# Optimization experiments

Hardware: AMD Instinct MI355X
Metric: run time of the kernel (lower is better)

Reference implementation:

```python
"""Hybrid diffusion / flow-matching backbone: 2 post-norm (DeepNorm) layers over latent tokens with an
un-noised context prefix sharing the same weights.

Layer 0 (even): one combined input projection -> [Hyena order-2 bidirectional long convolution (512 ch) |
  windowed GQA with per-head sink and 2-D axial rotary (8 q heads, 2 kv heads)] -> concat -> one output proj.
Layer 1 (odd):  one combined input projection -> [bidirectional RWKV-7 time mixing (8 heads x 64) |
  bidirectional chunked gated DeltaNet (4 heads x 128)] -> concat -> one output proj.
Every layer: x <- LN(alpha*x + gate*mixer(mod(x))); x <- LN(alpha*x + gate*sqrelu_mlp(mod(x))).
adaLN shift/scale/gate come from SiLU(c) (latent) or SiLU(c_ctx) (context) through a per-layer linear map.

Inputs: x (BATCH, SEQ, D_MODEL), c (BATCH, D_MODEL), ctx (BATCH, CTX_LEN, D_MODEL), c_ctx (D_MODEL,), weights.
Output: latent stream (BATCH, SEQ, D_MODEL).
"""
import math
import jax, jax.numpy as jnp
from jax import lax

D_MODEL = 1024
BATCH = 32
SEQ = 2048
DEPTH = 2

GRID_W = 64
CTX_LEN = 256
MIX_W = D_MODEL
D_FF = 4 * D_MODEL
N_EVEN = (DEPTH + 1) // 2
N_ODD = DEPTH // 2
DEEPNORM_ALPHA = (2.0 * DEPTH) ** 0.25
DEEPNORM_BETA = (8.0 * DEPTH) ** -0.25
LN_EPS = 1e-5
N_MOD = 6

HY_W = MIX_W // 2
HY_SHORT = 3
HY_BANDS = 16
HY_PE_DIM = 2 * HY_BANDS + 1
HY_FFN = 64
HY_DECAY_MIN = -math.log(1e-2) / 1.5
HY_DECAY_MAX = -math.log(1e-2) / 0.3

HEAD_DIM = 64
SWA_HEADS = (MIX_W - HY_W) // HEAD_DIM
SWA_KV_HEADS = 2
SWA_GROUP = SWA_HEADS // SWA_KV_HEADS
WINDOW = 128
SWA_BLOCK = 128
ROPE_BASE = 10000.0

E_HY_COLS = 3 * HY_W
E_Q_COLS = SWA_HEADS * HEAD_DIM
E_KV_COLS = SWA_KV_HEADS * HEAD_DIM
E_IN_COLS = E_HY_COLS + E_Q_COLS + 2 * E_KV_COLS

RW_HEAD = 64
RW_W = MIX_W // 2
RW_HEADS = RW_W // RW_HEAD
RW_DECAY_LORA = 64
RW_AAA_LORA = 64
RW_GATE_LORA = 128
RW_GN_EPS = 64e-5
RW_COLS = 3 * RW_W + 2 * RW_DECAY_LORA + 2 * RW_AAA_LORA + RW_GATE_LORA

DN_HEAD = 128
DN_W = MIX_W - RW_W
DN_HEADS = DN_W // DN_HEAD
DN_SHORT = 3
DN_CHUNK = 64
DN_COLS = 4 * DN_W + 4 * DN_HEADS
O_IN_COLS = RW_COLS + DN_COLS


F32 = jnp.float32


def layer_norm(x, g, b):
    xf = x.astype(F32)
    mu = jnp.mean(xf, -1, keepdims=True)
    var = jnp.mean(jnp.square(xf - mu), -1, keepdims=True)
    return ((xf - mu) * lax.rsqrt(var + LN_EPS) * g + b).astype(x.dtype)


def l2_normalize(t, eps=1e-6):
    tf = t.astype(F32)
    return tf * lax.rsqrt(jnp.sum(tf * tf, -1, keepdims=True) + eps)


def centred_conv(u, w):
    """Depthwise centred convolution along tokens with zero padding. u (B,L,C), w (K,C), K odd."""
    width = w.shape[0]
    pad = width // 2
    L = u.shape[1]
    up = jnp.pad(u, ((0, 0), (pad, pad), (0, 0)))
    out = up[:, 0:L] * w[0]
    for j in range(1, width):
        out = out + up[:, j:j + L] * w[j]
    return out


def sq_relu_mlp(h, w1, w2):
    return jnp.square(jax.nn.relu(h @ w1)) @ w2


def hyena_filters(L, w1, b1, w2, b2, freq, w3, decay):
    """Implicit filters for a sequence of length L: FFN(sinusoidal pos features) * exp-decay window.
    Returns forward (offsets 0..L-1) and backward (offsets -0..-(L-1)) filters, each (L, HY_W)."""
    t = jnp.arange(L, dtype=F32)
    t_norm = t / max(L - 1, 1)
    bands = jnp.linspace(1e-4, HY_BANDS - 1, HY_BANDS, dtype=F32)
    ang = 2.0 * math.pi * t[:, None] * bands[None, :] / L
    pe = jnp.concatenate([t_norm[:, None], jnp.cos(ang), -jnp.sin(ang)], axis=-1)
    h = jnp.sin(freq * (pe @ w1 + b1))
    h = jnp.sin(freq * (h @ w2 + b2))
    h = (h @ w3) * jnp.exp(-t_norm[:, None] * jnp.abs(decay))
    return h[:, :HY_W], h[:, HY_W:]


def bidir_long_conv(u, h_fwd, h_bwd, bias):
    """y[t] = sum_{s<=t} h_fwd[t-s] u[s] + sum_{s>t} h_bwd[s-t] u[s] + bias*u[t], via one size-2L FFT."""
    L = u.shape[1]
    k = jnp.concatenate([h_fwd, jnp.zeros_like(h_fwd[:1]), h_bwd[:0:-1]], axis=0)
    uf = jnp.fft.rfft(u.astype(F32), n=2 * L, axis=1)
    kf = jnp.fft.rfft(k.astype(F32), n=2 * L, axis=0)
    y = jnp.fft.irfft(uf * kf[None], n=2 * L, axis=1)[:, :L]
    return (y + u.astype(F32) * bias).astype(u.dtype)


def hyena_mixer(p, conv_w, w1, b1, w2, b2, freq, w3, decay, bias):
    """p (B,L,3*HY_W) projected columns -> (B,L,HY_W): x0 * (h conv (x1 * v))."""
    z = centred_conv(p, conv_w)
    x0, x1, v = jnp.split(z, 3, axis=-1)
    h_f, h_b = hyena_filters(p.shape[1], w1, b1, w2, b2, freq, w3, decay)
    return x0 * bidir_long_conv(x1 * v, h_f, h_b, bias)


def axial_rope(t):
    """t (B,L,H,HEAD_DIM): first half of dims rotated by grid row, second half by grid column."""
    L = t.shape[1]
    pos = jnp.arange(L, dtype=jnp.int32)
    half = HEAD_DIM // 2
    quarter = half // 2
    inv_freq = ROPE_BASE ** (-jnp.arange(quarter, dtype=F32) / quarter)
    tf = t.astype(F32)

    def rot(u, p):
        ang = p.astype(F32)[:, None] * inv_freq[None, :]
        cos = jnp.cos(ang)[None, :, None, :]
        sin = jnp.sin(ang)[None, :, None, :]
        u1, u2 = u[..., :quarter], u[..., quarter:]
        return jnp.concatenate([u1 * cos - u2 * sin, u1 * sin + u2 * cos], axis=-1)

    out = jnp.concatenate([rot(tf[..., :half], pos // GRID_W), rot(tf[..., half:], pos % GRID_W)], axis=-1)
    return out.astype(t.dtype)


def sink_softmax(s, sink):
    """s (B,HKV,G,Q,K) float32 logits; sink (HKV,G): softmax over keys plus one value-less sink logit."""
    sk = sink.astype(F32)[None, :, :, None, None]
    m = jnp.maximum(jnp.max(s, -1, keepdims=True), sk)
    p = jnp.exp(s - m)
    return p / (jnp.sum(p, -1, keepdims=True) + jnp.exp(sk - m))


def windowed_attention_latent(q, k, v, kc, vc, sink):
    """q (B,L,HKV,G,d) ; k,v (B,L,HKV,d) ; kc,vc (B,CTX,HKV,d).
    Each latent query reads latent keys with |i-j| <= WINDOW plus all context keys in one softmax."""
    bsz, L = q.shape[0], q.shape[1]
    n_blk = L // SWA_BLOCK
    span = SWA_BLOCK + 2 * WINDOW
    scale = HEAD_DIM ** -0.5
    kp = jnp.pad(k, ((0, 0), (WINDOW, WINDOW), (0, 0), (0, 0)))
    vp = jnp.pad(v, ((0, 0), (WINDOW, WINDOW), (0, 0), (0, 0)))

    def one_block(b):
        start = b * SWA_BLOCK
        qb = lax.dynamic_slice_in_dim(q, start, SWA_BLOCK, axis=1)
        kb = lax.dynamic_slice_in_dim(kp, start, span, axis=1)
        vb = lax.dynamic_slice_in_dim(vp, start, span, axis=1)
        qpos = start + jnp.arange(SWA_BLOCK)
        kpos = start - WINDOW + jnp.arange(span)
        ok = (jnp.abs(qpos[:, None] - kpos[None, :]) <= WINDOW) & (kpos[None, :] >= 0) & (kpos[None, :] < L)
        s_loc = jnp.einsum('bqhgd,bkhd->bhgqk', qb, kb).astype(F32) * scale
        s_loc = jnp.where(ok, s_loc, -jnp.inf)
        s_ctx = jnp.einsum('bqhgd,bchd->bhgqc', qb, kc).astype(F32) * scale
        p = sink_softmax(jnp.concatenate([s_loc, s_ctx], axis=-1), sink).astype(v.dtype)
        return (jnp.einsum('bhgqk,bkhd->bqhgd', p[..., :span], vb)
                + jnp.einsum('bhgqc,bchd->bqhgd', p[..., span:], vc))

    o = lax.map(one_block, jnp.arange(n_blk))
    return jnp.moveaxis(o, 0, 1).reshape(bsz, L, SWA_HEADS * HEAD_DIM)


def context_attention(qc, kc, vc, sink):
    """Context queries attend to all context keys (no window, no position) plus the sink."""
    bsz, Lc = qc.shape[0], qc.shape[1]
    s = jnp.einsum('bqhgd,bchd->bhgqc', qc, kc).astype(F32) * (HEAD_DIM ** -0.5)
    p = sink_softmax(s, sink).astype(vc.dtype)
    return jnp.einsum('bhgqc,bchd->bqhgd', p, vc).reshape(bsz, Lc, SWA_HEADS * HEAD_DIM)


def split_swa(p):
    bsz, L = p.shape[0], p.shape[1]
    o1 = E_HY_COLS
    o2 = o1 + E_Q_COLS
    o3 = o2 + E_KV_COLS
    q = p[..., o1:o2].reshape(bsz, L, SWA_HEADS, HEAD_DIM)
    k = p[..., o2:o3].reshape(bsz, L, SWA_KV_HEADS, HEAD_DIM)
    v = p[..., o3:].reshape(bsz, L, SWA_KV_HEADS, HEAD_DIM)
    return q, k, v


def even_mixer(h_lat, h_ctx, w_in, w_out, hy_conv, hy_w1, hy_b1, hy_w2, hy_b2, hy_freq, hy_w3,
               hy_decay, hy_bias, sink, ctx_out):
    bsz, L = h_lat.shape[0], h_lat.shape[1]
    Lc = h_ctx.shape[1]
    p_lat = h_lat @ w_in
    p_ctx = h_ctx @ w_in
    sink_g = sink.reshape(SWA_KV_HEADS, SWA_GROUP)
    q, k, v = split_swa(p_lat)
    qc, kc, vc = split_swa(p_ctx)
    q = axial_rope(q).reshape(bsz, L, SWA_KV_HEADS, SWA_GROUP, HEAD_DIM)
    k = axial_rope(k)
    y_a = hyena_mixer(p_lat[..., :E_HY_COLS], hy_conv, hy_w1, hy_b1, hy_w2, hy_b2, hy_freq, hy_w3,
                      hy_decay, hy_bias)
    y_b = windowed_attention_latent(q, k, v, kc, vc, sink_g)
    y_lat = jnp.concatenate([y_a, y_b], axis=-1) @ w_out
    if not ctx_out:
        return y_lat, None
    yc_a = hyena_mixer(p_ctx[..., :E_HY_COLS], hy_conv, hy_w1, hy_b1, hy_w2, hy_b2, hy_freq, hy_w3,
                       hy_decay, hy_bias)
    yc_b = context_attention(qc.reshape(bsz, Lc, SWA_KV_HEADS, SWA_GROUP, HEAD_DIM), kc, vc, sink_g)
    y_ctx = jnp.concatenate([yc_a, yc_b], axis=-1) @ w_out
    return y_lat, y_ctx


def _heads(t):
    return t.astype(F32).reshape(t.shape[0], t.shape[1], RW_HEADS, RW_HEAD)


def rwkv7_features(p, mu, w0, w2, a0, a2, g2, k_k, k_a):
    """p (B,L,RW_COLS). Centred token shift, then r,k,v, per-direction decay / in-context rate, gate."""
    bsz, L = p.shape[0], p.shape[1]
    pp = jnp.pad(p, ((0, 0), (1, 1), (0, 0)))
    p = p + mu * (0.5 * (pp[:, :-2] + pp[:, 2:]) - p)
    o1, o2, o3 = RW_W, 2 * RW_W, 3 * RW_W
    o4 = o3 + 2 * RW_DECAY_LORA
    o5 = o4 + 2 * RW_AAA_LORA
    r, k, v = p[..., :o1], p[..., o1:o2], p[..., o2:o3]
    wd = p[..., o3:o4].reshape(bsz, L, 2, RW_DECAY_LORA)
    ad = p[..., o4:o5].reshape(bsz, L, 2, RW_AAA_LORA)
    gd = p[..., o5:]
    w_log = -jax.nn.softplus(-(w0 + jnp.einsum('bldr,drc->bldc', jnp.tanh(wd), w2))) - 0.5
    decay = jnp.exp(-jnp.exp(w_log.astype(F32)))
    a = jax.nn.sigmoid(a0 + jnp.einsum('bldr,drc->bldc', ad, a2))
    g = jax.nn.sigmoid(gd) @ g2
    kk = l2_normalize((k * k_k).reshape(bsz, L, RW_HEADS, RW_HEAD)).reshape(bsz, L, RW_W)
    k_dir = k[:, :, None] * (1.0 + (a - 1.0) * k_a)
    b_dir = kk[:, :, None] * a
    return r, v, g, kk, decay, k_dir, b_dir


def rwkv7_scan(r, decay, k, v, kk, b, s0, reverse):
    """S_t = S_{t-1} (diag(w_t) - kk_t^T b_t) + v_t^T k_t ; y_t = S_t r_t. Inputs (B,L,H,N), s0 (B,H,Nv,Nk)."""
    def step(S, inp):
        r_t, w_t, k_t, v_t, kk_t, b_t = inp
        sa = jnp.einsum('bhvk,bhk->bhv', S, kk_t)
        S = S * w_t[:, :, None, :] - sa[..., None] * b_t[:, :, None, :] + v_t[..., None] * k_t[:, :, None, :]
        return S, jnp.einsum('bhvk,bhk->bhv', S, r_t)

    xs = tuple(jnp.moveaxis(t, 1, 0) for t in (r, decay, k, v, kk, b))
    S, ys = lax.scan(step, s0, xs, reverse=reverse)
    return jnp.moveaxis(ys, 0, 1), S


def rwkv7_direction(f_lat, f_ctx, d, s0, r_k):
    """One direction: context scan from zero, latent scan from the final context state."""
    reverse = d == 1

    def run(f, s_init):
        r, v, g, kk, decay, k_dir, b_dir = f
        rh, vh, kh = _heads(r), _heads(v), _heads(k_dir[:, :, d])
        y, s = rwkv7_scan(rh, _heads(decay[:, :, d]), kh, vh, _heads(kk), _heads(b_dir[:, :, d]), s_init, reverse)
        bonus = jnp.sum(rh * kh * r_k, -1, keepdims=True) * vh
        return y, bonus, s

    yc, bc, s_ctx = run(f_ctx, s0)
    yl, bl, _ = run(f_lat, s_ctx)
    return yl, bl, yc, bc


def rwkv7_output(y, bonus, g, gn_g, gn_b):
    bsz, L = y.shape[0], y.shape[1]
    mu = jnp.mean(y, -1, keepdims=True)
    var = jnp.mean(jnp.square(y - mu), -1, keepdims=True)
    yn = ((y - mu) * lax.rsqrt(var + RW_GN_EPS)).reshape(bsz, L, RW_W) * gn_g + gn_b
    return ((yn + bonus.reshape(bsz, L, RW_W)) * g).astype(g.dtype)


def rwkv7_mixer(p_lat, p_ctx, mu, w0, w2, a0, a2, g2, k_k, k_a, r_k, gn_g, gn_b, ctx_out):
    f_lat = rwkv7_features(p_lat, mu, w0, w2, a0, a2, g2, k_k, k_a)
    f_ctx = rwkv7_features(p_ctx, mu, w0, w2, a0, a2, g2, k_k, k_a)
    s_zero = jnp.zeros((p_lat.shape[0], RW_HEADS, RW_HEAD, RW_HEAD), F32)
    yl_f, bl_f, yc_f, bc_f = rwkv7_direction(f_lat, f_ctx, 0, s_zero, r_k)
    yl_b, bl_b, yc_b, bc_b = rwkv7_direction(f_lat, f_ctx, 1, s_zero, r_k)
    y_lat = rwkv7_output(yl_f + yl_b, bl_f + bl_b, f_lat[2], gn_g, gn_b)
    y_ctx = rwkv7_output(yc_f + yc_b, bc_f + bc_b, f_ctx[2], gn_g, gn_b) if ctx_out else None
    return y_lat, y_ctx


def gdn_features(p, conv_w, A_log, dt_bias):
    """p (B,L,DN_COLS) -> q,k (l2-normed, B,L,H,dk), v (B,L,H,dv), z gate, log-decay and beta (B,L,2,H)."""
    bsz, L = p.shape[0], p.shape[1]
    qkv = jax.nn.silu(centred_conv(p[..., :3 * DN_W], conv_w))
    q, k, v = jnp.split(qkv, 3, axis=-1)
    q = l2_normalize(q.reshape(bsz, L, DN_HEADS, DN_HEAD)) * (DN_HEAD ** -0.5)
    k = l2_normalize(k.reshape(bsz, L, DN_HEADS, DN_HEAD))
    v = v.reshape(bsz, L, DN_HEADS, DN_HEAD).astype(F32)
    z = p[..., 3 * DN_W:4 * DN_W]
    gates = p[..., 4 * DN_W:].astype(F32).reshape(bsz, L, 2, 2, DN_HEADS)
    g_log = -jnp.exp(A_log) * jax.nn.softplus(gates[:, :, 0] + dt_bias)
    beta = jax.nn.sigmoid(gates[:, :, 1])
    return q, k, v, z, g_log, beta


def gdn_chunked(q, k, v, g_log, beta, s0):
    """Gated delta rule S_t = a_t (I - b_t k_t k_t^T) S_{t-1} + b_t k_t v_t^T, o_t = S_t^T q_t,
    evaluated chunk-wise (WY form). q,k (B,L,H,dk) ; v (B,L,H,dv) ; g_log,beta (B,L,H) ; s0 (B,H,dk,dv)."""
    bsz, L = q.shape[0], q.shape[1]
    C = DN_CHUNK
    n = L // C

    def chunks(t):
        return jnp.moveaxis(t.reshape(bsz, n, C, *t.shape[2:]), 2, 3)

    qc, kc, vc = chunks(q), chunks(k), chunks(v)
    G = jnp.cumsum(chunks(g_log), axis=-1)
    bc = chunks(beta)
    causal = jnp.tril(jnp.ones((C, C), bool))
    strict = jnp.tril(jnp.ones((C, C), bool), -1)
    diff = G[..., :, None] - G[..., None, :]
    decay_mat = jnp.where(causal, jnp.exp(jnp.where(causal, diff, 0.0)), 0.0)
    A = jnp.where(strict, bc[..., :, None] * jnp.einsum('bnhid,bnhjd->bnhij', kc, kc) * decay_mat, 0.0)
    T = A + jnp.eye(C, dtype=F32)
    u0 = lax.linalg.triangular_solve(T, bc[..., None] * vc, left_side=True, lower=True, unit_diagonal=True)
    w = lax.linalg.triangular_solve(T, (bc * jnp.exp(G))[..., None] * kc, left_side=True, lower=True,
                                    unit_diagonal=True)
    qk = jnp.einsum('bnhid,bnhjd->bnhij', qc, kc) * decay_mat
    q_dec = qc * jnp.exp(G)[..., None]
    k_dec = kc * jnp.exp(G[..., -1:] - G)[..., None]
    g_end = jnp.exp(G[..., -1])

    def step(S, inp):
        u0_c, w_c, qk_c, q_c, k_c, ge = inp
        u = u0_c - jnp.einsum('bhck,bhkv->bhcv', w_c, S)
        o = jnp.einsum('bhck,bhkv->bhcv', q_c, S) + jnp.einsum('bhij,bhjv->bhiv', qk_c, u)
        S = ge[..., None, None] * S + jnp.einsum('bhck,bhcv->bhkv', k_c, u)
        return S, o

    xs = tuple(jnp.moveaxis(t, 1, 0) for t in (u0, w, qk, q_dec, k_dec, g_end))
    S, o = lax.scan(step, s0, xs)
    o = jnp.moveaxis(jnp.moveaxis(o, 0, 1), 2, 3).reshape(bsz, L, DN_HEADS, DN_HEAD)
    return o, S


def gdn_run(f, d, s0):
    q, k, v, z, g_log, beta = f
    g_d, b_d = g_log[:, :, d], beta[:, :, d]
    if d == 0:
        return gdn_chunked(q, k, v, g_d, b_d, s0)
    flip = lambda t: jnp.flip(t, axis=1)
    o, S = gdn_chunked(flip(q), flip(k), flip(v), flip(g_d), flip(b_d), s0)
    return flip(o), S


def gdn_output(o, z, norm_g):
    bsz, L = o.shape[0], o.shape[1]
    on = o * lax.rsqrt(jnp.mean(o * o, -1, keepdims=True) + 1e-6) * norm_g
    return (on.reshape(bsz, L, DN_W) * jax.nn.silu(z.astype(F32))).astype(z.dtype)


def gdn_mixer(p_lat, p_ctx, conv_w, A_log, dt_bias, norm_g, ctx_out):
    f_lat = gdn_features(p_lat, conv_w, A_log, dt_bias)
    f_ctx = gdn_features(p_ctx, conv_w, A_log, dt_bias)
    s_zero = jnp.zeros((p_lat.shape[0], DN_HEADS, DN_HEAD, DN_HEAD), F32)
    oc_f, sc_f = gdn_run(f_ctx, 0, s_zero)
    ol_f, _ = gdn_run(f_lat, 0, sc_f)
    oc_b, sc_b = gdn_run(f_ctx, 1, s_zero)
    ol_b, _ = gdn_run(f_lat, 1, sc_b)
    y_lat = gdn_output(ol_f + ol_b, f_lat[3], norm_g)
    y_ctx = gdn_output(oc_f + oc_b, f_ctx[3], norm_g) if ctx_out else None
    return y_lat, y_ctx


def odd_mixer(h_lat, h_ctx, w_in, w_out, rw_mu, rw_w0, rw_w2, rw_a0, rw_a2, rw_g2, rw_kk, rw_ka, rw_rk,
              rw_lnx_g, rw_lnx_b, dn_conv, dn_A_log, dn_dt_bias, dn_norm_g, ctx_out):
    p_lat = h_lat @ w_in
    p_ctx = h_ctx @ w_in
    yc_l, yc_c = rwkv7_mixer(p_lat[..., :RW_COLS], p_ctx[..., :RW_COLS], rw_mu, rw_w0, rw_w2, rw_a0, rw_a2,
                             rw_g2, rw_kk, rw_ka, rw_rk, rw_lnx_g, rw_lnx_b, ctx_out)
    yd_l, yd_c = gdn_mixer(p_lat[..., RW_COLS:], p_ctx[..., RW_COLS:], dn_conv, dn_A_log, dn_dt_bias,
                           dn_norm_g, ctx_out)
    y_lat = jnp.concatenate([yc_l, yd_l], axis=-1) @ w_out
    y_ctx = jnp.concatenate([yc_c, yd_c], axis=-1) @ w_out if ctx_out else None
    return y_lat, y_ctx


def setup_inputs(seed: int = 0) -> dict:
    key = jax.random.key(seed)
    keys = iter(jax.random.split(key, 64))

    def normal(shape, std):
        return std * jax.random.normal(next(keys), shape, F32)

    def uniform(shape, lo, hi):
        return jax.random.uniform(next(keys), shape, F32, lo, hi)

    dt = jnp.exp(uniform((N_ODD, 2, DN_HEADS), math.log(1e-3), math.log(1e-1)))
    return {
        "x": normal((BATCH, SEQ, D_MODEL), 1.0),
        "c": normal((BATCH, D_MODEL), 1.0),
        "ctx": normal((BATCH, CTX_LEN, D_MODEL), 1.0),
        "c_ctx": normal((D_MODEL,), 1.0),
        "mod_w": normal((DEPTH, D_MODEL, N_MOD * D_MODEL), 0.5 * D_MODEL ** -0.5),
        "mod_b": normal((DEPTH, N_MOD * D_MODEL), 0.02),
        "ln_g": 1.0 + normal((DEPTH, 2, D_MODEL), 0.02),
        "ln_b": normal((DEPTH, 2, D_MODEL), 0.02),
        "mlp_w1": normal((DEPTH, D_MODEL, D_FF), D_MODEL ** -0.5),
        "mlp_w2": normal((DEPTH, D_FF, D_MODEL), DEEPNORM_BETA * D_FF ** -0.5),
        "e_w_in": normal((N_EVEN, D_MODEL, E_IN_COLS), D_MODEL ** -0.5),
        "e_w_out": normal((N_EVEN, MIX_W, D_MODEL), DEEPNORM_BETA * MIX_W ** -0.5),
        "hy_conv": normal((N_EVEN, HY_SHORT, E_HY_COLS), HY_SHORT ** -0.5),
        "hy_ffn_w1": normal((N_EVEN, HY_PE_DIM, HY_FFN), HY_PE_DIM ** -0.5),
        "hy_ffn_b1": normal((N_EVEN, HY_FFN), 0.1),
        "hy_ffn_w2": normal((N_EVEN, HY_FFN, HY_FFN), HY_FFN ** -0.5),
        "hy_ffn_b2": normal((N_EVEN, HY_FFN), 0.1),
        "hy_sin_freq": 1.0 + normal((N_EVEN, HY_FFN), 0.1),
        "hy_ffn_w3": normal((N_EVEN, HY_FFN, 2 * HY_W), HY_FFN ** -0.5),
        "hy_decay": jnp.linspace(HY_DECAY_MIN, HY_DECAY_MAX, 2 * HY_W, dtype=F32)
                    * (1.0 + normal((N_EVEN, 2 * HY_W), 0.05)),
        "hy_bias": normal((N_EVEN, HY_W), 1.0),
        "attn_sink": normal((N_EVEN, SWA_HEADS), 0.5),
        "o_w_in": normal((N_ODD, D_MODEL, O_IN_COLS), D_MODEL ** -0.5),
        "o_w_out": normal((N_ODD, MIX_W, D_MODEL), DEEPNORM_BETA * MIX_W ** -0.5),
        "rw_mu": 0.5 + normal((N_ODD, RW_COLS), 0.1),
        "rw_w0": jnp.linspace(-6.0, -1.0, RW_W, dtype=F32) + normal((N_ODD, 2, RW_W), 0.1),
        "rw_w2": normal((N_ODD, 2, RW_DECAY_LORA, RW_W), 0.5 * RW_DECAY_LORA ** -0.5),
        "rw_a0": normal((N_ODD, 2, RW_W), 0.1),
        "rw_a2": normal((N_ODD, 2, RW_AAA_LORA, RW_W), 0.5 * RW_AAA_LORA ** -0.5),
        "rw_g2": normal((N_ODD, RW_GATE_LORA, RW_W), RW_GATE_LORA ** -0.5),
        "rw_kk": 0.85 + normal((N_ODD, RW_W), 0.05),
        "rw_ka": 1.0 + normal((N_ODD, RW_W), 0.05),
        "rw_rk": normal((N_ODD, RW_HEADS, RW_HEAD), 0.1),
        "rw_lnx_g": 1.0 + normal((N_ODD, RW_W), 0.02),
        "rw_lnx_b": normal((N_ODD, RW_W), 0.02),
        "dn_conv": normal((N_ODD, DN_SHORT, 3 * DN_W), DN_SHORT ** -0.5),
        "dn_A_log": jnp.log(uniform((N_ODD, 2, DN_HEADS), 1.0, 16.0)),
        "dn_dt_bias": dt + jnp.log(-jnp.expm1(-dt)),
        "dn_norm_g": 1.0 + normal((N_ODD, DN_HEAD), 0.02),
    }


def reference(x, c, ctx, c_ctx, mod_w, mod_b, ln_g, ln_b, mlp_w1, mlp_w2, e_w_in, e_w_out, hy_conv,
              hy_ffn_w1, hy_ffn_b1, hy_ffn_w2, hy_ffn_b2, hy_sin_freq, hy_ffn_w3, hy_decay, hy_bias, attn_sink,
              o_w_in, o_w_out, rw_mu, rw_w0, rw_w2, rw_a0, rw_a2, rw_g2, rw_kk, rw_ka, rw_rk, rw_lnx_g,
              rw_lnx_b, dn_conv, dn_A_log, dn_dt_bias, dn_norm_g):
    alpha = DEEPNORM_ALPHA
    for i in range(DEPTH):
        ctx_out = i != DEPTH - 1
        m_lat = jax.nn.silu(c) @ mod_w[i] + mod_b[i]
        m_ctx = jax.nn.silu(c_ctx) @ mod_w[i] + mod_b[i]
        sh1, sc1, g1, sh2, sc2, g2 = jnp.split(m_lat[:, None, :], N_MOD, axis=-1)
        csh1, csc1, cg1, csh2, csc2, cg2 = jnp.split(m_ctx, N_MOD, axis=-1)
        h_lat = x * (1.0 + sc1) + sh1
        h_ctx = ctx * (1.0 + csc1) + csh1
        j = i // 2
        if i % 2 == 0:
            y_lat, y_ctx = even_mixer(h_lat, h_ctx, e_w_in[j], e_w_out[j], hy_conv[j], hy_ffn_w1[j], hy_ffn_b1[j],
                                      hy_ffn_w2[j], hy_ffn_b2[j], hy_sin_freq[j], hy_ffn_w3[j], hy_decay[j],
                                      hy_bias[j], attn_sink[j], ctx_out)
        else:
            y_lat, y_ctx = odd_mixer(h_lat, h_ctx, o_w_in[j], o_w_out[j], rw_mu[j], rw_w0[j], rw_w2[j], rw_a0[j],
                                     rw_a2[j], rw_g2[j], rw_kk[j], rw_ka[j], rw_rk[j], rw_lnx_g[j], rw_lnx_b[j],
                                     dn_conv[j], dn_A_log[j], dn_dt_bias[j], dn_norm_g[j], ctx_out)
        x = layer_norm(alpha * x + g1 * y_lat, ln_g[i, 0], ln_b[i, 0])
        x = layer_norm(alpha * x + g2 * sq_relu_mlp(x * (1.0 + sc2) + sh2, mlp_w1[i], mlp_w2[i]),
                       ln_g[i, 1], ln_b[i, 1])
        if ctx_out:
            ctx = layer_norm(alpha * ctx + cg1 * y_ctx, ln_g[i, 0], ln_b[i, 0])
            ctx = layer_norm(alpha * ctx + cg2 * sq_relu_mlp(ctx * (1.0 + csc2) + csh2, mlp_w1[i], mlp_w2[i]),
                             ln_g[i, 1], ln_b[i, 1])
    return x
```

## Files before the change

kernel.hip:

```cpp
#include <hip/hip_runtime.h>
#include <hip/hip_cooperative_groups.h>
#include <cstdio>
#include <cstdint>
namespace cg = cooperative_groups;

typedef unsigned short u16;
typedef __attribute__((ext_vector_type(8))) short bf16x8;
typedef __attribute__((ext_vector_type(4))) float f32x4;
typedef __attribute__((ext_vector_type(16))) float f32x16;

#define DEV __device__ __forceinline__

constexpr int NLAT = 65536, NCTX = 8192, NTOK = 73728;
constexpr int PS0 = 2304;
constexpr int PS1 = 4096;
constexpr int DNO = 1920;
constexpr float ALPHA = 1.4142135623730951f;

constexpr size_t OFF_WIN0 = 0;
constexpr size_t OFF_WOUT0 = OFF_WIN0 + (size_t)2304 * 1024 * 2;
constexpr size_t OFF_W1_0 = OFF_WOUT0 + (size_t)1024 * 1024 * 2;
constexpr size_t OFF_W1_1 = OFF_W1_0 + (size_t)4096 * 1024 * 2;
constexpr size_t OFF_W2_0 = OFF_W1_1 + (size_t)4096 * 1024 * 2;
constexpr size_t OFF_W2_1 = OFF_W2_0 + (size_t)4096 * 1024 * 2;
constexpr size_t OFF_WIN1 = OFF_W2_1 + (size_t)4096 * 1024 * 2;
constexpr size_t OFF_WOUT1 = OFF_WIN1 + (size_t)4096 * 1024 * 2;
constexpr size_t OFF_MODV = OFF_WOUT1 + (size_t)1024 * 1024 * 2;
constexpr size_t OFF_KR2048 = OFF_MODV + (size_t)2 * 33 * 6144 * 4;
constexpr size_t OFF_KR256 = OFF_KR2048 + (size_t)512 * 4096 * 2;
constexpr size_t OFF_ROPE = OFF_KR256 + (size_t)512 * 512 * 2;
constexpr size_t OFF_BSUM = OFF_ROPE + 8192;
constexpr size_t OFF_G2T = OFF_BSUM + (size_t)65536 * 16 * 4;
constexpr size_t OFF_BAR = OFF_G2T + (size_t)512 * 128 * 2;
constexpr size_t OFF_X = (size_t)64 << 20;
constexpr size_t OFF_HY = OFF_X + (size_t)NTOK * 1024 * 2;
constexpr size_t OFF_BIG = OFF_HY + (size_t)NTOK * 1024 * 2;
constexpr size_t WS_NEED = OFF_BIG + (size_t)NTOK * 4096 * 2;
static_assert(OFF_BAR + 16384 <= OFF_X, "ws map");
constexpr size_t SO_U = 0;
constexpr size_t SO_X0 = SO_U + (size_t)512 * 32 * 2048 * 2;
constexpr size_t SO_UC = SO_X0 + (size_t)512 * 32 * 2048 * 2;
constexpr size_t SO_X0C = SO_UC + (size_t)512 * 32 * 256 * 2;

struct Params {
  const float *x, *c, *ctx, *c_ctx, *mod_w, *mod_b, *ln_g, *ln_b, *mlp_w1, *mlp_w2, *e_w_in, *e_w_out, *hy_conv,
      *hy_w1, *hy_b1, *hy_w2, *hy_b2, *hy_freq, *hy_w3, *hy_decay, *hy_bias, *attn_sink, *o_w_in, *o_w_out,
      *rw_mu, *rw_w0, *rw_w2, *rw_a0, *rw_a2, *rw_g2, *rw_kk, *rw_ka, *rw_rk, *rw_lnx_g, *rw_lnx_b,
      *dn_conv, *dn_A_log, *dn_dt_bias, *dn_norm_g;
  float* out;
  char* ws;
};

DEV u16 f2bf(float f) { unsigned u = __float_as_uint(f); u += 0x7fffu + ((u >> 16) & 1u); return (u16)(u >> 16); }
DEV float bf2f(u16 h) { return __uint_as_float(((unsigned)h) << 16); }
DEV float bflo(unsigned u) { return __uint_as_float(u << 16); }
DEV float bfhi(unsigned u) { return __uint_as_float(u & 0xffff0000u); }
DEV unsigned pack2(float a, float b) { return (unsigned)f2bf(a) | ((unsigned)f2bf(b) << 16); }
DEV void unpack8(const uint4& v, float* f) {
  f[0] = bflo(v.x); f[1] = bfhi(v.x); f[2] = bflo(v.y); f[3] = bfhi(v.y);
  f[4] = bflo(v.z); f[5] = bfhi(v.z); f[6] = bflo(v.w); f[7] = bfhi(v.w);
}
DEV uint4 pack8(const float* f) {
  uint4 v; v.x = pack2(f[0], f[1]); v.y = pack2(f[2], f[3]); v.z = pack2(f[4], f[5]); v.w = pack2(f[6], f[7]); return v;
}
DEV int modrow(int r) { return r < NLAT ? (r >> 11) : 32; }
DEV float sigm(float x) { return 1.f / (1.f + __expf(-x)); }
DEV float silu(float x) { return x / (1.f + __expf(-x)); }
DEV float softplus(float x) { return fmaxf(x, 0.f) + __logf(1.f + __expf(-fabsf(x))); }
DEV float fast_tanh(float x) { return 1.f - 2.f / (1.f + __expf(2.f * x)); }
DEV float wave_sum(float v) {
#pragma unroll
  for (int o = 32; o > 0; o >>= 1) v += __shfl_xor(v, o, 64);
  return v;
}

DEV void transpose_tile(const float* __restrict__ src, int K, int N, int Npad, u16* __restrict__ dst, int tile,
                               u16* sm) {
  const int tid = threadIdx.x;
  const int ntn = Npad >> 6;
  const int tk = tile / ntn, tn = tile - tk * ntn;
  const int n = tid & 63, kq = tid >> 6;
  const int gn = tn * 64 + n;
#pragma unroll 4
  for (int i = 0; i < 16; ++i) {
    int k = kq + 4 * i;
    float v = (gn < N) ? src[(size_t)(tk * 64 + k) * N + gn] : 0.f;
    sm[n * 66 + k] = f2bf(v);
  }
  __syncthreads();
  const int n2 = tid >> 2, q = tid & 3;
  const unsigned* s32 = (const unsigned*)sm + (n2 * 66 + q * 16) / 2;
  uint4 a, b;
  a.x = s32[0]; a.y = s32[1]; a.z = s32[2]; a.w = s32[3];
  b.x = s32[4]; b.y = s32[5]; b.z = s32[6]; b.w = s32[7];
  u16* d = dst + (size_t)(tn * 64 + n2) * K + tk * 64 + q * 16;
  *(uint4*)d = a;
  *(uint4*)(d + 8) = b;
  __syncthreads();
}

DEV void modv_item(const Params& p, int it, float* sl) {
  const int tid = threadIdx.x;
  const int l = it / 288, rem = it % 288, cc = rem / 3, rg = rem % 3;
  for (int idx = tid; idx < 11 * 1024; idx += 256) {
    int r = rg * 11 + (idx >> 10), k = idx & 1023;
    float cv = (r < 32) ? p.c[r * 1024 + k] : p.c_ctx[k];
    sl[idx] = cv / (1.f + expf(-cv));
  }
  __syncthreads();
  const int cl = tid & 63, kg = tid >> 6;
  const int col = cc * 64 + cl;
  float acc[11];
#pragma unroll
  for (int r = 0; r < 11; ++r) acc[r] = 0.f;
  const float* w = p.mod_w + (size_t)l * 1024 * 6144 + (size_t)(kg * 256) * 6144 + col;
#pragma unroll 8
  for (int k = 0; k < 256; ++k) {
    float wv = w[(size_t)k * 6144];
#pragma unroll
    for (int r = 0; r < 11; ++r) acc[r] += sl[r * 1024 + kg * 256 + k] * wv;
  }
  __syncthreads();
  float* red = sl;
#pragma unroll
  for (int r = 0; r < 11; ++r) red[(kg * 11 + r) * 64 + cl] = acc[r];
  __syncthreads();
  for (int idx = tid; idx < 11 * 64; idx += 256) {
    int r = idx >> 6, c2 = idx & 63;
    float v = red[(0 * 11 + r) * 64 + c2] + red[(1 * 11 + r) * 64 + c2] + red[(2 * 11 + r) * 64 + c2] + red[(3 * 11 + r) * 64 + c2];
    int gcol = cc * 64 + c2;
    ((float*)(p.ws + OFF_MODV))[(size_t)(l * 33 + rg * 11 + r) * 6144 + gcol] = v + p.mod_b[l * 6144 + gcol];
  }
  __syncthreads();
}

DEV void filter_item(const Params& p, int it, float* sm) {
  const int L = it < 2048 ? 2048 : 256;
  const int t = it < 2048 ? it : it - 2048;
  u16* R = (u16*)(p.ws + (L == 2048 ? OFF_KR2048 : OFF_KR256));
  float* pe = sm; float* h1 = sm + 64; float* h2 = sm + 128;
  const int tid = threadIdx.x;
  const float tn = (float)t / (float)(L - 1);
  if (tid < 33) {
    float v;
    if (tid == 0) v = tn;
    else {
      int i = (tid - 1) & 15;
      double band = 1e-4 + (double)i * ((15.0 - 1e-4) / 15.0);
      double ang = 2.0 * 3.14159265358979323846 * (double)t * band / (double)L;
      v = (tid <= 16) ? (float)cos(ang) : (float)(-sin(ang));
    }
    pe[tid] = v;
  }
  __syncthreads();
  if (tid < 64) {
    float acc = p.hy_b1[tid];
#pragma unroll 11
    for (int i = 0; i < 33; ++i) acc += pe[i] * p.hy_w1[i * 64 + tid];
    h1[tid] = sinf(p.hy_freq[tid] * acc);
  }
  __syncthreads();
  if (tid < 64) {
    float acc = p.hy_b2[tid];
#pragma unroll 16
    for (int i = 0; i < 64; ++i) acc += h1[i] * p.hy_w2[i * 64 + tid];
    h2[tid] = sinf(p.hy_freq[tid] * acc);
  }
  __syncthreads();
#pragma unroll 1
  for (int q = 0; q < 4; ++q) {
    int o = tid + 256 * q;
    float acc = 0.f;
#pragma unroll 16
    for (int i = 0; i < 64; ++i) acc += h2[i] * p.hy_w3[i * 1024 + o];
    float val = acc * expf(-tn * fabsf(p.hy_decay[o]));
    if (o < 512) {
      if (t == 0) val += p.hy_bias[o];
      R[(size_t)o * 2 * L + L - t] = f2bf(val);
    } else {
      int c = o - 512;
      if (t >= 1) R[(size_t)c * 2 * L + L + t] = f2bf(val);
      else R[(size_t)c * 2 * L] = 0;
    }
  }
  __syncthreads();
}

DEV void phase_prep(const Params& p, char* smem) {
  constexpr int T_IN0 = 16 * 36, T_OUT = 16 * 16, T_W = 16 * 64;
  constexpr int E0 = T_IN0, E1 = E0 + T_OUT, E2 = E1 + T_W, E3 = E2 + T_W, E4 = E3 + T_W, E5 = E4 + T_W,
                E6 = E5 + T_W, E7 = E6 + T_OUT, E8 = E7 + 576, E9 = E8 + 2304, E10 = E9 + 1, E11 = E10 + 16;
  for (int it = blockIdx.x; it < E11; it += gridDim.x) {
    if (it >= E10) transpose_tile(p.rw_g2, 128, 512, 512, (u16*)(p.ws + OFF_G2T), it - E10, (u16*)smem);
    else if (it < E0) transpose_tile(p.e_w_in, 1024, 2304, 2304, (u16*)(p.ws + OFF_WIN0), it, (u16*)smem);
    else if (it < E1) transpose_tile(p.e_w_out, 1024, 1024, 1024, (u16*)(p.ws + OFF_WOUT0), it - E0, (u16*)smem);
    else if (it < E2) transpose_tile(p.mlp_w1, 1024, 4096, 4096, (u16*)(p.ws + OFF_W1_0), it - E1, (u16*)smem);
    else if (it < E3) transpose_tile(p.mlp_w1 + (size_t)1024 * 4096, 1024, 4096, 4096, (u16*)(p.ws + OFF_W1_1), it - E2, (u16*)smem);
    else if (it < E4) transpose_tile(p.mlp_w2, 4096, 1024, 1024, (u16*)(p.ws + OFF_W2_0), it - E3, (u16*)smem);
    else if (it < E5) transpose_tile(p.mlp_w2 + (size_t)1024 * 4096, 4096, 1024, 1024, (u16*)(p.ws + OFF_W2_1), it - E4, (u16*)smem);
    else if (it < E6) transpose_tile(p.o_w_in, 1024, 3984, 4096, (u16*)(p.ws + OFF_WIN1), it - E5, (u16*)smem);
    else if (it < E7) transpose_tile(p.o_w_out, 1024, 1024, 1024, (u16*)(p.ws + OFF_WOUT1), it - E6, (u16*)smem);
    else if (it < E8) modv_item(p, it - E7, (float*)smem);
    else if (it < E9) filter_item(p, it - E8, (float*)smem);
    else {
      float2* tab = (float2*)(p.ws + OFF_ROPE);
      for (int q = 0; q < 4; ++q) {
        int e = threadIdx.x * 4 + q;
        int pos = e >> 4, i = e & 15;
        float inv = powf(10000.f, -(float)i / 16.f);
        float ang = (float)pos * inv;
        tab[e] = make_float2(cosf(ang), sinf(ang));
      }
    }
  }
}

DEV void phase_init(const Params& p) {
  const float* mv = (const float*)(p.ws + OFF_MODV);
  u16* X = (u16*)(p.ws + OFF_X);
  u16* HM = (u16*)(p.ws + OFF_HY);
  const size_t total = (size_t)NTOK * 128;
  for (size_t i = (size_t)blockIdx.x * 256 + threadIdx.x; i < total; i += (size_t)gridDim.x * 256) {
    int r = (int)(i >> 7), c8 = (int)(i & 127) * 8;
    const float* src = r < NLAT ? p.x + (size_t)r * 1024 + c8 : p.ctx + (size_t)(r - NLAT) * 1024 + c8;
    float4 v0 = *(const float4*)src, v1 = *(const float4*)(src + 4);
    const float* m = mv + (size_t)modrow(r) * 6144 + c8;
    float4 h0 = *(const float4*)m, h1 = *(const float4*)(m + 4);
    float4 s0 = *(const float4*)(m + 1024), s1 = *(const float4*)(m + 1028);
    float f[8] = {v0.x, v0.y, v0.z, v0.w, v1.x, v1.y, v1.z, v1.w};
    float sh[8] = {h0.x, h0.y, h0.z, h0.w, h1.x, h1.y, h1.z, h1.w};
    float sc[8] = {s0.x, s0.y, s0.z, s0.w, s1.x, s1.y, s1.z, s1.w};
    float g[8];
#pragma unroll
    for (int j = 0; j < 8; ++j) g[j] = f[j] * (1.f + sc[j]) + sh[j];
    *(uint4*)(X + (size_t)r * 1024 + c8) = pack8(f);
    *(uint4*)(HM + (size_t)r * 1024 + c8) = pack8(g);
  }
}

template <int EPI>
DEV void gemm_phase(const u16* __restrict__ A, int lda, const u16* __restrict__ Bt, int K, int M, int N,
                           u16* __restrict__ C, int ldc, const float* __restrict__ gate, char* smem) {
  const int tid = threadIdx.x, lane = tid & 63, wave = tid >> 6;
  const int wm = wave >> 1, wn = wave & 1;
  const int fr = lane & 15, fq = lane >> 4;
  const int tn = N >> 7, tiles = (M >> 7) * tn;
  const int nk = K >> 6;
  const int drow = wave * 8 + (lane >> 3);
  const int dchunk = (lane & 7) ^ ((drow >> 1) & 7);
  const size_t lda32 = (size_t)lda * 32, ldb32 = (size_t)K * 32;
  const int sw = fr >> 1;
  const bool xcd_order = (gridDim.x & 7) == 0 && ((M >> 7) & 63) == 0;
  const int per_xcd = tiles >> 3;
  const int nloc = gridDim.x >> 3;
  for (int it = blockIdx.x; it < tiles; it += gridDim.x) {
    int tm_i, tn_i;
    if (xcd_order) {
      const int x = it & 7;
      const int local = it >> 3;
      const int mg = local / (8 * tn), r = local - mg * 8 * tn;
      tn_i = r >> 3;
      tm_i = x * (per_xcd / tn) + mg * 8 + (r & 7);
    } else { tm_i = it / tn; tn_i = it - tm_i * tn; }
    const int m0 = tm_i << 7, n0 = tn_i << 7;
    const u16* ag = A + (size_t)(m0 + drow) * lda + dchunk * 8;
    const u16* bg = Bt + (size_t)(n0 + drow) * K + dchunk * 8;
    f32x4 acc[4][4];
#pragma unroll
    for (int i = 0; i < 4; ++i)
#pragma unroll
      for (int j = 0; j < 4; ++j) acc[i][j] = (f32x4){0.f, 0.f, 0.f, 0.f};
#define G_ISSUE(KT, ST)                                                                                  \
  {                                                                                                      \
    const u16* a2 = ag + (KT)*64;                                                                        \
    const u16* b2 = bg + (KT)*64;                                                                        \
    char* la = smem + (ST)*32768 + wave * 1024;                                                          \
    _Pragma("unroll") for (int j = 0; j < 4; ++j) {                                                      \
      __builtin_amdgcn_global_load_lds((const unsigned*)(a2 + j * lda32), (unsigned*)(la + j * 4096), 16, 0, 0);          \
      __builtin_amdgcn_global_load_lds((const unsigned*)(b2 + j * ldb32), (unsigned*)(la + 16384 + j * 4096), 16, 0, 0);  \
    }                                                                                                    \
  }
    G_ISSUE(0, 0)
    for (int kt = 0; kt < nk; ++kt) {
      asm volatile("s_waitcnt vmcnt(0)" ::: "memory");
      __syncthreads();
      if (kt + 1 < nk) G_ISSUE(kt + 1, (kt + 1) & 1)
      const u16* As = (const u16*)(smem + (kt & 1) * 32768);
      const u16* Bs = As + 8192;
#pragma unroll
      for (int ks = 0; ks < 2; ++ks) {
        bf16x8 af[4], bfr[4];
        const int pos = ((ks * 4 + fq) ^ sw) * 8;
#pragma unroll
        for (int i = 0; i < 4; ++i) {
          af[i] = *(const bf16x8*)(As + (wm * 64 + i * 16 + fr) * 64 + pos);
          bfr[i] = *(const bf16x8*)(Bs + (wn * 64 + i * 16 + fr) * 64 + pos);
        }
        __builtin_amdgcn_s_setprio(1);
#pragma unroll
        for (int i = 0; i < 4; ++i)
#pragma unroll
          for (int j = 0; j < 4; ++j)
            acc[i][j] = __builtin_amdgcn_mfma_f32_16x16x32_bf16(af[i], bfr[j], acc[i][j], 0, 0, 0);
        __builtin_amdgcn_s_setprio(0);
      }
    }
#undef G_ISSUE
    __syncthreads();
    u16* Cs = (u16*)smem;
#pragma unroll
    for (int i = 0; i < 4; ++i)
#pragma unroll
      for (int j = 0; j < 4; ++j)
#pragma unroll
        for (int e = 0; e < 4; ++e) {
          float v = acc[i][j][e];
          if (EPI == 1) { v = fmaxf(v, 0.f); v = v * v; }
          Cs[(wm * 64 + i * 16 + fq * 4 + e) * 136 + wn * 64 + j * 16 + fr] = f2bf(v);
        }
    __syncthreads();
#pragma unroll 2
    for (int q = 0; q < 8; ++q) {
      const int chunk = tid + q * 256;
      const int row = chunk >> 4, cc = chunk & 15;
      uint4 cv = *(const uint4*)(Cs + row * 136 + cc * 8);
      u16* dst = C + (size_t)(m0 + row) * ldc + n0 + cc * 8;
      if (EPI == 2) {
        float a[8], xo[8], y[8];
        unpack8(cv, a);
        unpack8(*(const uint4*)dst, xo);
        const float* gr = gate + (size_t)modrow(m0 + row) * 6144 + n0 + cc * 8;
        float4 g0 = *(const float4*)gr, g1 = *(const float4*)(gr + 4);
        float gg[8] = {g0.x, g0.y, g0.z, g0.w, g1.x, g1.y, g1.z, g1.w};
#pragma unroll
        for (int j = 0; j < 8; ++j) y[j] = ALPHA * xo[j] + gg[j] * a[j];
        cv = pack8(y);
      }
      *(uint4*)dst = cv;
    }
    __syncthreads();
  }
}

template <bool FINAL>
DEV void ln_phase(const Params& p, int M, const float* __restrict__ g, const float* __restrict__ b,
                         const float* __restrict__ modl  , int shi, int sci) {
  u16* X = (u16*)(p.ws + OFF_X);
  u16* HM = (u16*)(p.ws + OFF_HY);
  const int lane = threadIdx.x & 63;
  const int gw = blockIdx.x * 4 + (threadIdx.x >> 6), nw = gridDim.x * 4;
  uint4 nx0 = make_uint4(0u, 0u, 0u, 0u), nx1 = nx0;
  if (gw < M) {
    nx0 = *(const uint4*)(X + (size_t)gw * 1024 + lane * 8);
    nx1 = *(const uint4*)(X + (size_t)gw * 1024 + 512 + lane * 8);
  }
  for (int row = gw; row < M; row += nw) {
    u16* xr = X + (size_t)row * 1024;
    float f[16];
    unpack8(nx0, f);
    unpack8(nx1, f + 8);
    if (row + nw < M) {
      nx0 = *(const uint4*)(xr + (size_t)nw * 1024 + lane * 8);
      nx1 = *(const uint4*)(xr + (size_t)nw * 1024 + 512 + lane * 8);
    }
    float s = 0.f, q = 0.f;
#pragma unroll
    for (int j = 0; j < 16; ++j) { s += f[j]; q += f[j] * f[j]; }
#pragma unroll
    for (int o = 32; o > 0; o >>= 1) { s += __shfl_xor(s, o, 64); q += __shfl_xor(q, o, 64); }
    const float mu = s * (1.f / 1024.f);
    const float rs = rsqrtf(fmaxf(q * (1.f / 1024.f) - mu * mu, 0.f) + 1e-5f);
#pragma unroll
    for (int j = 0; j < 16; ++j) f[j] -= mu;
#pragma unroll
    for (int hh = 0; hh < 2; ++hh) {
      const int c0 = hh * 512 + lane * 8;
      float y[8];
#pragma unroll
      for (int j = 0; j < 8; ++j) y[j] = f[hh * 8 + j] * rs * g[c0 + j] + b[c0 + j];
      if (FINAL) {
        float* o = p.out + (size_t)row * 1024 + c0;
        *(float4*)o = make_float4(y[0], y[1], y[2], y[3]);
        *(float4*)(o + 4) = make_float4(y[4], y[5], y[6], y[7]);
      } else {
        *(uint4*)(xr + c0) = pack8(y);
        const float* m = modl + (size_t)modrow(row) * 6144;
        float h[8];
#pragma unroll
        for (int j = 0; j < 8; ++j) h[j] = y[j] * (1.f + m[sci * 1024 + c0 + j]) + m[shi * 1024 + c0 + j];
        *(uint4*)(HM + (size_t)row * 1024 + c0) = pack8(h);
      }
    }
  }
}

DEV void hyprep_item(const Params& p, int it, char* smem) {
  u16* su = (u16*)smem;
  u16* sx = su + 64 * 66;
  const u16* P = (const u16*)(p.ws + OFF_BIG);
  const int tid = threadIdx.x;
  const int ct = it & 7, st = it >> 3;
  int b, t0, L, rowbase;
  u16 *U, *X0;
  if (st < 1024) { b = st >> 5; t0 = (st & 31) * 64; L = 2048; rowbase = b * 2048;
    U = (u16*)((char*)p.out + SO_U); X0 = (u16*)((char*)p.out + SO_X0); }
  else { int s2 = st - 1024; b = s2 >> 2; t0 = (s2 & 3) * 64; L = 256; rowbase = NLAT + b * 256;
    U = (u16*)((char*)p.out + SO_UC); X0 = (u16*)((char*)p.out + SO_X0C); }
  const int c0 = ct * 64;
  {
    const int t = tid >> 2, cq = tid & 3;
    float z[3][16];
#pragma unroll
    for (int g = 0; g < 3; ++g)
#pragma unroll
      for (int j = 0; j < 16; ++j) z[g][j] = 0.f;
#pragma unroll
    for (int tap = 0; tap < 3; ++tap) {
      const int tt = t0 + t + tap - 1;
      if (tt >= 0 && tt < L) {
#pragma unroll
        for (int g = 0; g < 3; ++g) {
          const int col = g * 512 + c0 + cq * 16;
          const u16* src = P + (size_t)(rowbase + tt) * PS0 + col;
          float f[16];
          unpack8(*(const uint4*)src, f);
          unpack8(*(const uint4*)(src + 8), f + 8);
          const float* w = p.hy_conv + tap * 1536 + col;
#pragma unroll
          for (int j = 0; j < 16; ++j) z[g][j] += f[j] * w[j];
        }
      }
    }
#pragma unroll
    for (int j = 0; j < 16; ++j) {
      su[t * 66 + cq * 16 + j] = f2bf(z[1][j] * z[2][j]);
      sx[t * 66 + cq * 16 + j] = f2bf(z[0][j]);
    }
  }
  __syncthreads();
  {
    const int c = tid >> 2, tq = tid & 3;
    unsigned wu[8], wx[8];
#pragma unroll
    for (int j = 0; j < 8; ++j) {
      wu[j] = (unsigned)su[(tq * 16 + 2 * j) * 66 + c] | ((unsigned)su[(tq * 16 + 2 * j + 1) * 66 + c] << 16);
      wx[j] = (unsigned)sx[(tq * 16 + 2 * j) * 66 + c] | ((unsigned)sx[(tq * 16 + 2 * j + 1) * 66 + c] << 16);
    }
    const size_t o = ((size_t)(c0 + c) * 32 + b) * L + t0 + tq * 16;
    *(uint4*)(U + o) = make_uint4(wu[0], wu[1], wu[2], wu[3]);
    *(uint4*)(U + o + 8) = make_uint4(wu[4], wu[5], wu[6], wu[7]);
    *(uint4*)(X0 + o) = make_uint4(wx[0], wx[1], wx[2], wx[3]);
    *(uint4*)(X0 + o + 8) = make_uint4(wx[4], wx[5], wx[6], wx[7]);
  }
  __syncthreads();
}

DEV void rope_item(const Params& p, int it) {
  u16* P = (u16*)(p.ws + OFF_BIG);
  const float2* tab = (const float2*)(p.ws + OFF_ROPE);
  const int task = it * 256 + threadIdx.x;
  const int row = task / 40, rem = task - row * 40;
  const int head = rem >> 2, pr = rem & 3;
  const int d0 = (pr >> 1) * 32 + (pr & 1) * 8;
  const int t = row & 2047;
  const int posc = (pr >> 1) ? (t & 63) : (t >> 6);
  const int fi0 = (pr & 1) * 8;
  u16* ptr = P + (size_t)row * PS0 + 1536 + head * 64 + d0;
  float u1[8], u2[8], o1[8], o2[8];
  unpack8(*(const uint4*)ptr, u1);
  unpack8(*(const uint4*)(ptr + 16), u2);
#pragma unroll
  for (int j = 0; j < 8; ++j) {
    float2 cs = tab[posc * 16 + fi0 + j];
    o1[j] = u1[j] * cs.x - u2[j] * cs.y;
    o2[j] = u1[j] * cs.y + u2[j] * cs.x;
  }
  *(uint4*)ptr = pack8(o1);
  *(uint4*)(ptr + 16) = pack8(o2);
}

DEV void phase_hyprep_rope(const Params& p, char* smem) {
  constexpr int NH = 9216, NR = 10240;
  for (int it = blockIdx.x; it < NH + NR; it += gridDim.x) {
    if (it < NH) hyprep_item(p, it, smem);
    else rope_item(p, it - NH);
  }
}

template <int L, int NT>
DEV void conv_item(const Params& p, int c, int th, char* smem) {
  const u16* R = (const u16*)(p.ws + (L == 2048 ? OFF_KR2048 : OFF_KR256)) + (size_t)c * 2 * L;
  const u16* U = (const u16*)((const char*)p.out + (L == 2048 ? SO_U : SO_UC));
  const u16* X0 = (const u16*)((const char*)p.out + (L == 2048 ? SO_X0 : SO_X0C));
  u16* Y = (u16*)(p.ws + OFF_HY);
  u16* Rs0 = (u16*)smem;
  u16* Rs1 = Rs0 + 2 * L + 8;
  const int tid = threadIdx.x, lane = tid & 63, wave = tid >> 6;
  for (int i = tid; i < 2 * L; i += 256) {
    Rs0[i] = R[i];
    Rs1[i] = (i + 1 < 2 * L) ? R[i + 1] : (u16)0;
  }
  __syncthreads();
  const int r = lane & 31, h = lane >> 5;
  const char* lanebase = (r & 1) ? (const char*)Rs1 + 2 * (8 * h - r + L - 1) : (const char*)Rs0 + 2 * (8 * h - r + L);
  const u16* Ub = U + ((size_t)c * 32 + r) * L + 8 * h;
  const int tw0 = th * 1024 + wave * NT * 32;
  f32x16 acc[NT];
#pragma unroll
  for (int i = 0; i < NT; ++i)
#pragma unroll
    for (int e = 0; e < 16; ++e) acc[i][e] = 0.f;
  uint4 nb = *(const uint4*)Ub;
  for (int st = 0; st < L / 16; ++st) {
    uint4 cur = nb;
    if (st + 1 < L / 16) nb = *(const uint4*)(Ub + (st + 1) * 16);
    bf16x8 bfrag = *(bf16x8*)&cur;
#pragma unroll
    for (int i = 0; i < NT; ++i) {
      const unsigned* ap = (const unsigned*)(lanebase + 2 * (st * 16 - (tw0 + i * 32)));
      uint4 av = make_uint4(ap[0], ap[1], ap[2], ap[3]);
      acc[i] = __builtin_amdgcn_mfma_f32_32x32x16_bf16(*(bf16x8*)&av, bfrag, acc[i], 0, 0, 0);
    }
  }
  const int rowbase = (L == 2048) ? r * 2048 : NLAT + r * 256;
#pragma unroll
  for (int i = 0; i < NT; ++i) {
#pragma unroll
    for (int g4 = 0; g4 < 4; ++g4) {
      const int tt = tw0 + i * 32 + 8 * g4 + 4 * h;
      uint2 xv = *(const uint2*)(X0 + ((size_t)c * 32 + r) * L + tt);
      float x0[4] = {bflo(xv.x), bfhi(xv.x), bflo(xv.y), bfhi(xv.y)};
#pragma unroll
      for (int e = 0; e < 4; ++e) Y[(size_t)(rowbase + tt + e) * 1024 + c] = f2bf(acc[i][g4 * 4 + e] * x0[e]);
    }
  }
  __syncthreads();
}

DEV void attn_item(const Params& p, int b, int hq, int qb, bool isctx, char* smem) {
  const u16* P = (const u16*)(p.ws + OFF_BIG);
  u16* Y = (u16*)(p.ws + OFF_HY);
  u16* Ks = (u16*)smem;
  u16* Vt = Ks + 64 * 72;
  const int tid = threadIdx.x, lane = tid & 63, wave = tid >> 6;
  const int nq = lane & 15, quad = lane >> 4;
  const int qrow = (isctx ? NLAT + b * 256 : b * 2048) + qb * 64 + wave * 16 + nq;
  const int qpos = qb * 64 + wave * 16 + nq;
  const int hkv = hq >> 2;
  const int kcol = 2048 + hkv * 64, vcol = 2176 + hkv * 64;
  bf16x8 qf[2];
#pragma unroll
  for (int ks = 0; ks < 2; ++ks)
    qf[ks] = *(const bf16x8*)(P + (size_t)qrow * PS0 + 1536 + hq * 64 + ks * 32 + quad * 8);
  float m = p.attn_sink[hq];
  float lsum = (quad == 0) ? 1.f : 0.f;
  f32x4 oacc[4];
#pragma unroll
  for (int n = 0; n < 4; ++n) oacc[n] = (f32x4){0.f, 0.f, 0.f, 0.f};
  const int nloc = isctx ? 0 : 5;
  for (int ti = 0; ti < nloc + 4; ++ti) {
    int krow0, k0 = 0;
    bool masked;
    if (ti < nloc) {
      k0 = qb * 64 - 128 + ti * 64;
      if (k0 < 0 || k0 >= 2048) continue;
      krow0 = b * 2048 + k0; masked = true;
    } else { krow0 = NLAT + b * 256 + (ti - nloc) * 64; masked = false; }
    __syncthreads();
    {
      const int key = tid >> 2, part = tid & 3;
      const u16* kp = P + (size_t)(krow0 + key) * PS0 + kcol + part * 16;
      const u16* vp = P + (size_t)(krow0 + key) * PS0 + vcol + part * 16;
      uint4 k0v = *(const uint4*)kp, k1v = *(const uint4*)(kp + 8);
      uint4 v0v = *(const uint4*)vp, v1v = *(const uint4*)(vp + 8);
      *(uint4*)(Ks + key * 72 + part * 16) = k0v;
      *(uint4*)(Ks + key * 72 + part * 16 + 8) = k1v;
      unsigned vw[8] = {v0v.x, v0v.y, v0v.z, v0v.w, v1v.x, v1v.y, v1v.z, v1v.w};
#pragma unroll
      for (int j = 0; j < 8; ++j) {
        Vt[(part * 16 + 2 * j) * 72 + key] = (u16)(vw[j] & 0xffffu);
        Vt[(part * 16 + 2 * j + 1) * 72 + key] = (u16)(vw[j] >> 16);
      }
    }
    __syncthreads();
    f32x4 s[4];
#pragma unroll
    for (int n = 0; n < 4; ++n) {
      s[n] = (f32x4){0.f, 0.f, 0.f, 0.f};
#pragma unroll
      for (int ks = 0; ks < 2; ++ks) {
        bf16x8 kf = *(const bf16x8*)(Ks + (n * 16 + nq) * 72 + ks * 32 + quad * 8);
        s[n] = __builtin_amdgcn_mfma_f32_16x16x32_bf16(kf, qf[ks], s[n], 0, 0, 0);
      }
    }
    float mx = -1e30f;
#pragma unroll
    for (int n = 0; n < 4; ++n)
#pragma unroll
      for (int e = 0; e < 4; ++e) {
        float v = s[n][e] * 0.125f;
        if (masked) {
          int kpos = k0 + n * 16 + quad * 4 + e;
          int d = qpos - kpos;
          if (d > 128 || d < -128) v = -1e30f;
        }
        s[n][e] = v;
        mx = fmaxf(mx, v);
      }
    mx = fmaxf(mx, __shfl_xor(mx, 16, 64));
    mx = fmaxf(mx, __shfl_xor(mx, 32, 64));
    const float mn = fmaxf(m, mx);
    const float al = __expf(m - mn);
    m = mn;
    float ps = 0.f;
#pragma unroll
    for (int n = 0; n < 4; ++n)
#pragma unroll
      for (int e = 0; e < 4; ++e) { float pv = __expf(s[n][e] - mn); s[n][e] = pv; ps += pv; }
    lsum = lsum * al + ps;
#pragma unroll
    for (int n = 0; n < 4; ++n)
#pragma unroll
      for (int e = 0; e < 4; ++e) oacc[n][e] *= al;
#pragma unroll
    for (int hh = 0; hh < 2; ++hh) {
      uint4 pw;
      pw.x = pack2(s[2 * hh][0], s[2 * hh][1]); pw.y = pack2(s[2 * hh][2], s[2 * hh][3]);
      pw.z = pack2(s[2 * hh + 1][0], s[2 * hh + 1][1]); pw.w = pack2(s[2 * hh + 1][2], s[2 * hh + 1][3]);
      bf16x8 pb = *(bf16x8*)&pw;
#pragma unroll
      for (int n = 0; n < 4; ++n) {
        const u16* vr = Vt + (n * 16 + nq) * 72 + quad * 4;
        uint2 va = *(const uint2*)(vr + (2 * hh) * 16);
        uint2 vb = *(const uint2*)(vr + (2 * hh + 1) * 16);
        uint4 vv = make_uint4(va.x, va.y, vb.x, vb.y);
        oacc[n] = __builtin_amdgcn_mfma_f32_16x16x32_bf16(*(bf16x8*)&vv, pb, oacc[n], 0, 0, 0);
      }
    }
  }
  lsum += __shfl_xor(lsum, 16, 64);
  lsum += __shfl_xor(lsum, 32, 64);
  const float inv = 1.f / lsum;
  u16* yo = Y + (size_t)qrow * 1024 + 512 + hq * 64 + quad * 4;
#pragma unroll
  for (int n = 0; n < 4; ++n) {
    uint2 w;
    w.x = pack2(oacc[n][0] * inv, oacc[n][1] * inv);
    w.y = pack2(oacc[n][2] * inv, oacc[n][3] * inv);
    *(uint2*)(yo + n * 16) = w;
  }
  __syncthreads();
}

DEV void phase_conv_attn(const Params& p, char* smem) {
  constexpr int N0 = 1024, N1 = N0 + 512, N2 = N1 + 8192, N3 = N2 + 1024;
  for (int it = blockIdx.x; it < N3; it += gridDim.x) {
    if (it < N0) conv_item<2048, 8>(p, it >> 1, it & 1, smem);
    else if (it < N1) conv_item<256, 2>(p, it - N0, 0, smem);
    else if (it < N2) { int a = it - N1; attn_item(p, a >> 8, (a >> 5) & 7, a & 31, false, smem); }
    else { int a = it - N2; attn_item(p, a >> 5, (a >> 2) & 7, a & 3, true, smem); }
  }
}

DEV void lds_wave_sync() {
  asm volatile("s_waitcnt lgkmcnt(0)" ::: "memory");
  __builtin_amdgcn_wave_barrier();
}

DEV void rwkv_item(const Params& p, int ri, char* smem) {
  const u16* P = (const u16*)(p.ws + OFF_BIG);
  u16* O4 = (u16*)p.out;
  float* BS = (float*)(p.ws + OFF_BSUM);
  const int tid0 = threadIdx.x;
  const int wp0 = tid0 >> 7;
  const int cid = ri * 2 + wp0;
  const int b = cid >> 4, d = (cid >> 3) & 1, h = cid & 7;
  f32x4 S[4][2];
#pragma unroll
  for (int i = 0; i < 4; ++i)
#pragma unroll
    for (int j = 0; j < 2; ++j) S[i][j] = (f32x4){0.f, 0.f, 0.f, 0.f};
  uint4 bw[2][4];
  float l0[4];
  {
    const int lane = tid0 & 63, wi = (tid0 >> 6) & 1, fr = lane & 15, fq = lane >> 4;
    const float* wsrc = (wi == 0 ? p.rw_w2 : p.rw_a2) + (size_t)d * 64 * 512 + h * 64;
    const float* bsrc = (wi == 0 ? p.rw_w0 : p.rw_a0) + d * 512 + h * 64;
#pragma unroll
    for (int nt = 0; nt < 4; ++nt) {
      l0[nt] = bsrc[nt * 16 + fr];
#pragma unroll
      for (int ks = 0; ks < 2; ++ks) {
        __builtin_amdgcn_sched_barrier(0);
        float f[8];
        const float* wp_ = wsrc + (size_t)(ks * 32 + fq * 8) * 512 + nt * 16 + fr;
#pragma unroll
        for (int j = 0; j < 8; ++j) f[j] = wp_[j * 512];
        bw[ks][nt] = pack8(f);
      }
    }
  }
  uint4 pre[5][3];
#define RW_LOAD(CI)                                                                                 \
  {                                                                                                 \
    const int seg_ = (CI) < 16 ? 0 : 1;                                                             \
    const int ch_ = seg_ ? (CI)-16 : (CI);                                                          \
    const int Ls_ = seg_ ? 2048 : 256;                                                              \
    const int rb_ = seg_ ? b * 2048 : NLAT + b * 256;                                               \
    const int sidx_ = ch_ * 16 + stt;                                                               \
    const int t_ = d == 0 ? sidx_ : Ls_ - 1 - sidx_;                                                \
    const u16* prow_ = P + (size_t)(rb_ + t_) * PS1 + spart * 8;                                    \
    _Pragma("unroll") for (int g = 0; g < 5; ++g) {                                                 \
      const int col_ = g < 3 ? g * 512 + h * 64 : (g == 3 ? 1536 + d * 64 : 1664 + d * 64);         \
      _Pragma("unroll") for (int tap = 0; tap < 3; ++tap) {                                         \
        const int tt_ = t_ + tap - 1;                                                               \
        if (tt_ >= 0 && tt_ < Ls_) pre[g][tap] = *(const uint4*)(prow_ + (ptrdiff_t)(tap - 1) * PS1 + col_); \
        else pre[g][tap] = make_uint4(0u, 0u, 0u, 0u);                                              \
      }                                                                                             \
    }                                                                                               \
  }
  {
    const int pt = tid0 & 127, stt = pt >> 3, spart = pt & 7;
    RW_LOAD(0)
  }
  for (int cidx = 0; cidx < 144; ++cidx) {
    asm volatile("" ::: "memory");
    int tid = tid0;
    asm volatile("" : "+v"(tid));
    const int lane = tid & 63, wave = tid >> 6, wp = wave >> 1, wi = wave & 1, pt = tid & 127;
    const int fr = lane & 15, fq = lane >> 4, stt = pt >> 3, spart = pt & 7;
    const int seg = cidx < 16 ? 0 : 1;
    const int ch = seg ? cidx - 16 : cidx;
    const int Ls = seg ? 2048 : 256;
    char* base = smem + wp * 32768;
    u16* RK = (u16*)base;
    u16* KD = RK + 1152;
    u16* KK = KD + 1152;
    u16* AB = KK + 1152;
    u16* VT = AB + 1152;
    float* LW = (float*)(base + 11264);
    u16* TW = (u16*)(base + 15360);
    u16* AD = TW + 1152;
    u16* BgCT = (u16*)(base + 19968);
    u16* KgCT = BgCT + 1024;
    float* gC = (float*)(base + 24064);
    float* Amat = (float*)(base + 24320) + wi * 256;
    u16* Tinv = (u16*)(base + 26368) + wi * 256;
    u16* BG = (u16*)(base + 27392);
    {
      const int o = stt * 72 + spart * 8;
#pragma unroll
      for (int g = 0; g < 5; ++g) {
        __builtin_amdgcn_sched_barrier(0);
        const int col = g < 3 ? g * 512 + h * 64 : (g == 3 ? 1536 + d * 64 : 1664 + d * 64);
        float pc[8], pp[8], pn[8], v[8];
        unpack8(pre[g][1], pc); unpack8(pre[g][0], pp); unpack8(pre[g][2], pn);
        const float* mu = p.rw_mu + col + spart * 8;
        float4 m0 = *(const float4*)mu, m1 = *(const float4*)(mu + 4);
        const float mm[8] = {m0.x, m0.y, m0.z, m0.w, m1.x, m1.y, m1.z, m1.w};
#pragma unroll
        for (int j = 0; j < 8; ++j) v[j] = pc[j] + mm[j] * (0.5f * (pp[j] + pn[j]) - pc[j]);
        if (g == 0) *(uint4*)(RK + o) = pack8(v);
        else if (g == 1) {
          *(uint4*)(KD + o) = pack8(v);
          const float* kkw = p.rw_kk + h * 64 + spart * 8;
          float kkv[8];
          float ss = 0.f;
#pragma unroll
          for (int j = 0; j < 8; ++j) { kkv[j] = v[j] * kkw[j]; ss += kkv[j] * kkv[j]; }
          ss += __shfl_xor(ss, 1, 64); ss += __shfl_xor(ss, 2, 64); ss += __shfl_xor(ss, 4, 64);
          const float inv = rsqrtf(ss + 1e-6f);
#pragma unroll
          for (int j = 0; j < 8; ++j) kkv[j] *= inv;
          *(uint4*)(KK + o) = pack8(kkv);
        } else if (g == 2) {
#pragma unroll
          for (int j = 0; j < 8; ++j) VT[(spart * 8 + j) * 16 + stt] = f2bf(v[j]);
        } else if (g == 3) {
#pragma unroll
          for (int j = 0; j < 8; ++j) v[j] = fast_tanh(v[j]);
          *(uint4*)(TW + o) = pack8(v);
        } else *(uint4*)(AD + o) = pack8(v);
      }
    }
    __syncthreads();
    if (cidx + 1 < 144) RW_LOAD(cidx + 1)
    {
      const u16* IN = wi == 0 ? TW : AD;
      bf16x8 af0 = *(const bf16x8*)(IN + fr * 72 + fq * 8);
      bf16x8 af1 = *(const bf16x8*)(IN + fr * 72 + 32 + fq * 8);
#pragma unroll
      for (int nt = 0; nt < 4; ++nt) {
        f32x4 o4 = (f32x4){0.f, 0.f, 0.f, 0.f};
        o4 = __builtin_amdgcn_mfma_f32_16x16x32_bf16(af0, *(bf16x8*)&bw[0][nt], o4, 0, 0, 0);
        o4 = __builtin_amdgcn_mfma_f32_16x16x32_bf16(af1, *(bf16x8*)&bw[1][nt], o4, 0, 0, 0);
#pragma unroll
        for (int e = 0; e < 4; ++e) {
          const float prev = l0[nt] + o4[e];
          const int t = fq * 4 + e, c = nt * 16 + fr;
          if (wi == 0) LW[t * 64 + c] = -__expf(-softplus(-prev) - 0.5f);
          else AB[t * 72 + c] = f2bf(sigm(prev));
        }
      }
    }
    __syncthreads();
    {
      const int c = lane;
      float cum = 0.f;
      if (wi == 0) {
#pragma unroll 4
        for (int t = 0; t < 16; ++t) {
          const float lw = LW[t * 64 + c];
          const float gp = __expf(cum);
          cum += lw;
          const float gi = __expf(-cum);
          const float kk = bf2f(KK[t * 72 + c]);
          const float a = bf2f(AB[t * 72 + c]);
          KK[t * 72 + c] = f2bf(kk * gp);
          BG[t * 72 + c] = f2bf(kk * a * gi);
        }
        const float gCv = __expf(cum);
        gC[c] = gCv;
#pragma unroll 4
        for (int t = 0; t < 16; ++t) BgCT[c * 16 + t] = f2bf(-bf2f(BG[t * 72 + c]) * gCv);
      } else {
        float* PR = (float*)TW;
        const float kac = p.rw_ka[h * 64 + c], rkc = p.rw_rk[h * 64 + c];
#pragma unroll 4
        for (int t = 0; t < 16; ++t) {
          const float lw = LW[t * 64 + c];
          cum += lw;
          const float g = __expf(cum), gi = __expf(-cum);
          const float r = bf2f(RK[t * 72 + c]);
          const float k = bf2f(KD[t * 72 + c]);
          const float a = bf2f(AB[t * 72 + c]);
          const float kd = k * (1.f + (a - 1.f) * kac);
          RK[t * 72 + c] = f2bf(r * g);
          KD[t * 72 + c] = f2bf(kd * gi);
          PR[t * 64 + c] = r * kd * rkc;
        }
        const float gCv = __expf(cum);
#pragma unroll 4
        for (int t = 0; t < 16; ++t) KgCT[c * 16 + t] = f2bf(bf2f(KD[t * 72 + c]) * gCv);
        lds_wave_sync();
        {
          const int t = lane >> 2, sg = lane & 3;
          const float4 q0 = *(const float4*)(PR + t * 64 + sg * 16), q1 = *(const float4*)(PR + t * 64 + sg * 16 + 4);
          const float4 q2 = *(const float4*)(PR + t * 64 + sg * 16 + 8), q3 = *(const float4*)(PR + t * 64 + sg * 16 + 12);
          float bsum = (q0.x + q0.y + q0.z + q0.w) + (q1.x + q1.y + q1.z + q1.w) + (q2.x + q2.y + q2.z + q2.w) + (q3.x + q3.y + q3.z + q3.w);
          bsum += __shfl_xor(bsum, 1, 64);
          bsum += __shfl_xor(bsum, 2, 64);
          if (seg == 1 && sg == 0) {
            const int sidx = ch * 16 + t;
            const int tpos = d == 0 ? sidx : 2047 - sidx;
            BS[(size_t)(b * 2048 + tpos) * 16 + h * 2 + d] = bsum;
          }
        }
      }
    }
    __syncthreads();
    __builtin_amdgcn_sched_barrier(0);
    {
      f32x4 XabT = (f32x4){0.f, 0.f, 0.f, 0.f}, XakT = XabT, XrbT = XabT, XrkT = XabT;
#pragma unroll
      for (int ks = 0; ks < 2; ++ks) {
        bf16x8 kkf = *(const bf16x8*)(KK + fr * 72 + ks * 32 + fq * 8);
        bf16x8 rgf = *(const bf16x8*)(RK + fr * 72 + ks * 32 + fq * 8);
        bf16x8 bgf = *(const bf16x8*)(BG + fr * 72 + ks * 32 + fq * 8);
        bf16x8 kgf = *(const bf16x8*)(KD + fr * 72 + ks * 32 + fq * 8);
        XabT = __builtin_amdgcn_mfma_f32_16x16x32_bf16(bgf, kkf, XabT, 0, 0, 0);
        XakT = __builtin_amdgcn_mfma_f32_16x16x32_bf16(kgf, kkf, XakT, 0, 0, 0);
        XrbT = __builtin_amdgcn_mfma_f32_16x16x32_bf16(bgf, rgf, XrbT, 0, 0, 0);
        XrkT = __builtin_amdgcn_mfma_f32_16x16x32_bf16(kgf, rgf, XrkT, 0, 0, 0);
      }
      {
        float am[4];
#pragma unroll
        for (int e = 0; e < 4; ++e) am[e] = (fq * 4 + e < fr) ? XabT[e] : 0.f;
        *(float4*)(Amat + fr * 16 + fq * 4) = make_float4(am[0], am[1], am[2], am[3]);
      }
      lds_wave_sync();
      if (lane < 16) {
        float x[16];
        x[0] = (lane == 0) ? 1.f : 0.f;
        float4 cur[4], nxt[4];
        cur[0] = *(const float4*)(Amat + 16);
        cur[1] = cur[0]; cur[2] = cur[0]; cur[3] = cur[0];
#pragma unroll
        for (int i = 1; i < 16; ++i) {
          __builtin_amdgcn_sched_barrier(0);
          if (i + 1 < 16) {
#pragma unroll
            for (int q = 0; q < (i + 4) / 4; ++q) nxt[q] = *(const float4*)(Amat + (i + 1) * 16 + q * 4);
          }
          float acc = (i == lane) ? 1.f : 0.f;
#pragma unroll
          for (int j = 0; j < i; ++j) {
            const float4 rv = cur[j >> 2];
            const float av = (j & 3) == 0 ? rv.x : ((j & 3) == 1 ? rv.y : ((j & 3) == 2 ? rv.z : rv.w));
            acc -= av * x[j];
          }
          x[i] = acc;
#pragma unroll
          for (int q = 0; q < 4; ++q) cur[q] = nxt[q];
        }
#pragma unroll
        for (int i = 0; i < 16; ++i) Tinv[i * 16 + lane] = f2bf(x[i]);
      }
      lds_wave_sync();
      f32x4 sa0[2], y0[2];
#pragma unroll
      for (int nt = 0; nt < 2; ++nt) { sa0[nt] = (f32x4){0.f, 0.f, 0.f, 0.f}; y0[nt] = (f32x4){0.f, 0.f, 0.f, 0.f}; }
#pragma unroll
      for (int x = 0; x < 2; ++x) {
        __builtin_amdgcn_sched_barrier(0);
        uint2 k0 = *(const uint2*)(KK + fr * 72 + 32 * x + fq * 4);
        uint2 k1 = *(const uint2*)(KK + fr * 72 + 32 * x + 16 + fq * 4);
        uint2 r0 = *(const uint2*)(RK + fr * 72 + 32 * x + fq * 4);
        uint2 r1 = *(const uint2*)(RK + fr * 72 + 32 * x + 16 + fq * 4);
        uint4 kw = make_uint4(k0.x, k0.y, k1.x, k1.y);
        uint4 rw = make_uint4(r0.x, r0.y, r1.x, r1.y);
#pragma unroll
        for (int nt = 0; nt < 2; ++nt) {
          uint4 sw;
          sw.x = pack2(S[2 * x][nt][0], S[2 * x][nt][1]); sw.y = pack2(S[2 * x][nt][2], S[2 * x][nt][3]);
          sw.z = pack2(S[2 * x + 1][nt][0], S[2 * x + 1][nt][1]); sw.w = pack2(S[2 * x + 1][nt][2], S[2 * x + 1][nt][3]);
          sa0[nt] = __builtin_amdgcn_mfma_f32_16x16x32_bf16(*(bf16x8*)&kw, *(bf16x8*)&sw, sa0[nt], 0, 0, 0);
          y0[nt] = __builtin_amdgcn_mfma_f32_16x16x32_bf16(*(bf16x8*)&rw, *(bf16x8*)&sw, y0[nt], 0, 0, 0);
        }
      }
      float ak[4], rb[4], rk[4];
#pragma unroll
      for (int e = 0; e < 4; ++e) {
        const int j = fq * 4 + e;
        ak[e] = (j < fr) ? XakT[e] : 0.f;
        rb[e] = (j <= fr) ? -XrbT[e] : 0.f;
        rk[e] = (j <= fr) ? XrkT[e] : 0.f;
      }
      const uint4 akw = make_uint4(pack2(ak[0], ak[1]), pack2(ak[2], ak[3]), 0u, 0u);
      const uint4 ybw = make_uint4(pack2(rb[0], rb[1]), pack2(rb[2], rb[3]), pack2(rk[0], rk[1]), pack2(rk[2], rk[3]));
      const uint2 tv = *(const uint2*)(Tinv + fr * 16 + fq * 4);
      const uint4 tw = make_uint4(tv.x, tv.y, 0u, 0u);
      uint4 sv[2];
#pragma unroll
      for (int nt = 0; nt < 2; ++nt) {
        const int vc = wi * 32 + nt * 16 + fr;
        const uint2 vt = *(const uint2*)(VT + vc * 16 + fq * 4);
        const uint4 vb = make_uint4(vt.x, vt.y, 0u, 0u);
        f32x4 rhs = __builtin_amdgcn_mfma_f32_16x16x32_bf16(*(bf16x8*)&akw, *(bf16x8*)&vb, sa0[nt], 0, 0, 0);
        const uint4 rw = make_uint4(pack2(rhs[0], rhs[1]), pack2(rhs[2], rhs[3]), 0u, 0u);
        f32x4 sa = __builtin_amdgcn_mfma_f32_16x16x32_bf16(*(bf16x8*)&tw, *(bf16x8*)&rw, (f32x4){0.f, 0.f, 0.f, 0.f}, 0, 0, 0);
        sv[nt] = make_uint4(pack2(sa[0], sa[1]), pack2(sa[2], sa[3]), vt.x, vt.y);
        f32x4 y = __builtin_amdgcn_mfma_f32_16x16x32_bf16(*(bf16x8*)&ybw, *(bf16x8*)&sv[nt], y0[nt], 0, 0, 0);
        if (seg == 1) {
#pragma unroll
          for (int e = 0; e < 4; ++e) {
            const int sidx = ch * 16 + fq * 4 + e;
            const int tpos = d == 0 ? sidx : 2047 - sidx;
            O4[((size_t)d * NLAT + b * 2048 + tpos) * 512 + h * 64 + vc] = f2bf(y[e]);
          }
        }
      }
#pragma unroll
      for (int mt = 0; mt < 4; ++mt) {
        __builtin_amdgcn_sched_barrier(0);
        const float4 g4 = *(const float4*)(gC + mt * 16 + fq * 4);
        const uint2 bv = *(const uint2*)(BgCT + (mt * 16 + fr) * 16 + fq * 4);
        const uint2 kv = *(const uint2*)(KgCT + (mt * 16 + fr) * 16 + fq * 4);
        const uint4 aw = make_uint4(bv.x, bv.y, kv.x, kv.y);
#pragma unroll
        for (int nt = 0; nt < 2; ++nt) {
          S[mt][nt][0] *= g4.x; S[mt][nt][1] *= g4.y; S[mt][nt][2] *= g4.z; S[mt][nt][3] *= g4.w;
          S[mt][nt] = __builtin_amdgcn_mfma_f32_16x16x32_bf16(*(bf16x8*)&aw, *(bf16x8*)&sv[nt], S[mt][nt], 0, 0, 0);
        }
      }
    }
    __syncthreads();
  }
#undef RW_LOAD
}

DEV void gdn_item(const Params& p, int gi, char* smem) {
  const u16* P = (const u16*)(p.ws + OFF_BIG);
  u16* O4 = (u16*)p.out;
  const int tid0 = threadIdx.x;
  const int b = gi >> 3, d = (gi >> 2) & 1, h = gi & 3;
  constexpr int BUFB = 23424;
  f32x4 S[8][2];
#pragma unroll
  for (int i = 0; i < 8; ++i)
#pragma unroll
    for (int j = 0; j < 2; ++j) S[i][j] = (f32x4){0.f, 0.f, 0.f, 0.f};
  const float negA = -__expf(p.dn_A_log[d * 4 + h]);
  const float dtb = p.dn_dt_bias[d * 4 + h];
  uint4 pre[3][3];
  float gpre0 = 0.f, gpre1 = 0.f;
#define GDN_LOAD(CI)                                                                               \
  {                                                                                                \
    const int seg_ = (CI) < 16 ? 0 : 1;                                                            \
    const int ch_ = seg_ ? (CI)-16 : (CI);                                                         \
    const int Ls_ = seg_ ? 2048 : 256;                                                             \
    const int rb_ = seg_ ? b * 2048 : NLAT + b * 256;                                              \
    const int sidx_ = ch_ * 16 + stt;                                                              \
    const int t_ = d == 0 ? sidx_ : Ls_ - 1 - sidx_;                                               \
    const u16* prow_ = P + (size_t)(rb_ + t_) * PS1 + DNO;                                         \
    _Pragma("unroll") for (int g = 0; g < 3; ++g) {                                                \
      const int col_ = g * 512 + h * 128 + spart * 8;                                              \
      _Pragma("unroll") for (int tap = 0; tap < 3; ++tap) {                                        \
        const int tt_ = t_ + tap - 1;                                                              \
        if (tt_ >= 0 && tt_ < Ls_) pre[g][tap] = *(const uint4*)(prow_ + (ptrdiff_t)(tap - 1) * PS1 + col_); \
        else pre[g][tap] = make_uint4(0u, 0u, 0u, 0u);                                             \
      }                                                                                            \
    }                                                                                              \
    if (wave == 0) {                                                                               \
      const int s2_ = ch_ * 16 + fr;                                                               \
      const int t2_ = d == 0 ? s2_ : Ls_ - 1 - s2_;                                                \
      const u16* gr_ = P + (size_t)(rb_ + t2_) * PS1 + DNO + 2048;                                 \
      gpre0 = bf2f(gr_[d * 4 + h]);                                                                \
      gpre1 = bf2f(gr_[8 + d * 4 + h]);                                                            \
    }                                                                                              \
  }
  {
    const int tid = tid0, lane = tid & 63, wave = tid >> 6, fr = lane & 15, stt = tid >> 4, spart = tid & 15;
    GDN_LOAD(0)
  }
  for (int cidx = 0; cidx < 144; ++cidx) {
    asm volatile("" ::: "memory");
    int tid = tid0;
    asm volatile("" : "+v"(tid));
    const int lane = tid & 63, wave = tid >> 6, fr = lane & 15, fq = lane >> 4, stt = tid >> 4, spart = tid & 15;
    char* buf = smem;
    u16* Kb = (u16*)buf;
    u16* Qb = Kb + 16 * 136;
    float* Vf = (float*)(buf + 8704);
    u16* KdT = (u16*)(buf + 17152);
    u16* Tinv = (u16*)(buf + 21248);
    u16* Pm = (u16*)(buf + 21760);
    float* Amat = (float*)(buf + 22272);
    float* Gs = (float*)(buf + 23296);
    float* Bs = Gs + 16;
#pragma unroll
    for (int g = 0; g < 3; ++g) {
      __builtin_amdgcn_sched_barrier(0);
      const int col = g * 512 + h * 128 + spart * 8;
      float z[8];
#pragma unroll
      for (int j = 0; j < 8; ++j) z[j] = 0.f;
#pragma unroll
      for (int tap = 0; tap < 3; ++tap) {
        __builtin_amdgcn_sched_barrier(0);
        float f[8];
        unpack8(pre[g][tap], f);
        const float* w = p.dn_conv + tap * 1536 + col;
        float4 w0 = *(const float4*)w, w1 = *(const float4*)(w + 4);
        z[0] += f[0] * w0.x; z[1] += f[1] * w0.y; z[2] += f[2] * w0.z; z[3] += f[3] * w0.w;
        z[4] += f[4] * w1.x; z[5] += f[5] * w1.y; z[6] += f[6] * w1.z; z[7] += f[7] * w1.w;
      }
      float ss = 0.f;
#pragma unroll
      for (int j = 0; j < 8; ++j) { z[j] = silu(z[j]); ss += z[j] * z[j]; }
      if (g < 2) {
        ss += __shfl_xor(ss, 1, 64); ss += __shfl_xor(ss, 2, 64); ss += __shfl_xor(ss, 4, 64); ss += __shfl_xor(ss, 8, 64);
        float sc = rsqrtf(ss + 1e-6f);
        if (g == 0) sc *= 0.08838834764831845f;
#pragma unroll
        for (int j = 0; j < 8; ++j) z[j] *= sc;
        *(uint4*)((g == 0 ? Qb : Kb) + stt * 136 + spart * 8) = pack8(z);
      } else {
        float* dst = Vf + stt * 132 + spart * 8;
        *(float4*)dst = make_float4(z[0], z[1], z[2], z[3]);
        *(float4*)(dst + 4) = make_float4(z[4], z[5], z[6], z[7]);
      }
    }
    if (wave == 0) {
      float g = negA * softplus(gpre0 + dtb);
#pragma unroll
      for (int o = 1; o < 16; o <<= 1) { float n = __shfl_up(g, o, 16); if (fr >= o) g += n; }
      if (lane < 16) { Gs[lane] = g; Bs[lane] = sigm(gpre1); }
    }
    __syncthreads();
    if (wave == 0) {
      f32x4 kk = (f32x4){0.f, 0.f, 0.f, 0.f};
#pragma unroll
      for (int ks = 0; ks < 4; ++ks) {
        bf16x8 kf = *(const bf16x8*)(Kb + fr * 136 + ks * 32 + fq * 8);
        kk = __builtin_amdgcn_mfma_f32_16x16x32_bf16(kf, kf, kk, 0, 0, 0);
      }
      const float Gj = Gs[fr];
#pragma unroll
      for (int e = 0; e < 4; ++e) {
        const int i = fq * 4 + e;
        const float a = (fr < i) ? Bs[i] * kk[e] * __expf(Gs[i] - Gj) : 0.f;
        Amat[i * 16 + fr] = a;
      }
      lds_wave_sync();
      if (lane < 16) {
        float x[16];
        x[0] = (lane == 0) ? 1.f : 0.f;
        float4 cur[4], nxt[4];
        cur[0] = *(const float4*)(Amat + 16);
        cur[1] = cur[0]; cur[2] = cur[0]; cur[3] = cur[0];
#pragma unroll
        for (int i = 1; i < 16; ++i) {
          __builtin_amdgcn_sched_barrier(0);
          if (i + 1 < 16) {
#pragma unroll
            for (int q = 0; q < (i + 4) / 4; ++q) nxt[q] = *(const float4*)(Amat + (i + 1) * 16 + q * 4);
          }
          float acc = (i == lane) ? 1.f : 0.f;
#pragma unroll
          for (int j = 0; j < i; ++j) {
            const float4 rv = cur[j >> 2];
            const float av = (j & 3) == 0 ? rv.x : ((j & 3) == 1 ? rv.y : ((j & 3) == 2 ? rv.z : rv.w));
            acc -= av * x[j];
          }
          x[i] = acc;
#pragma unroll
          for (int q = 0; q < 4; ++q) cur[q] = nxt[q];
        }
#pragma unroll
        for (int i = 0; i < 16; ++i) Tinv[i * 16 + lane] = f2bf(x[i]);
      }
    } else if (wave == 1) {
      f32x4 qk = (f32x4){0.f, 0.f, 0.f, 0.f};
#pragma unroll
      for (int ks = 0; ks < 4; ++ks) {
        bf16x8 qf = *(const bf16x8*)(Qb + fr * 136 + ks * 32 + fq * 8);
        bf16x8 kf = *(const bf16x8*)(Kb + fr * 136 + ks * 32 + fq * 8);
        qk = __builtin_amdgcn_mfma_f32_16x16x32_bf16(qf, kf, qk, 0, 0, 0);
      }
      const float Gj = Gs[fr];
#pragma unroll
      for (int e = 0; e < 4; ++e) {
        const int t = fq * 4 + e;
        const float v = (fr <= t) ? qk[e] * __expf(Gs[t] - Gj) : 0.f;
        Pm[t * 16 + fr] = f2bf(v);
      }
    } else {
      const int k = tid - 128;
      const float GC = Gs[15];
      unsigned w[8];
#pragma unroll
      for (int j = 0; j < 8; ++j) {
        __builtin_amdgcn_sched_barrier(0);
        float v0 = bf2f(Kb[(2 * j) * 136 + k]) * __expf(GC - Gs[2 * j]);
        float v1 = bf2f(Kb[(2 * j + 1) * 136 + k]) * __expf(GC - Gs[2 * j + 1]);
        w[j] = pack2(v0, v1);
      }
      *(uint4*)(KdT + k * 16) = make_uint4(w[0], w[1], w[2], w[3]);
      *(uint4*)(KdT + k * 16 + 8) = make_uint4(w[4], w[5], w[6], w[7]);
    }
    __builtin_amdgcn_sched_barrier(0);
    f32x4 ksv[2], qsv[2];
#pragma unroll
    for (int nt = 0; nt < 2; ++nt) { ksv[nt] = (f32x4){0.f, 0.f, 0.f, 0.f}; qsv[nt] = (f32x4){0.f, 0.f, 0.f, 0.f}; }
#pragma unroll
    for (int x = 0; x < 4; ++x) {
      __builtin_amdgcn_sched_barrier(0);
      uint2 k0 = *(const uint2*)(Kb + fr * 136 + 32 * x + fq * 4);
      uint2 k1 = *(const uint2*)(Kb + fr * 136 + 32 * x + 16 + fq * 4);
      uint2 q0 = *(const uint2*)(Qb + fr * 136 + 32 * x + fq * 4);
      uint2 q1 = *(const uint2*)(Qb + fr * 136 + 32 * x + 16 + fq * 4);
      uint4 kw = make_uint4(k0.x, k0.y, k1.x, k1.y);
      uint4 qw = make_uint4(q0.x, q0.y, q1.x, q1.y);
#pragma unroll
      for (int nt = 0; nt < 2; ++nt) {
        uint4 sw;
        sw.x = pack2(S[2 * x][nt][0], S[2 * x][nt][1]); sw.y = pack2(S[2 * x][nt][2], S[2 * x][nt][3]);
        sw.z = pack2(S[2 * x + 1][nt][0], S[2 * x + 1][nt][1]); sw.w = pack2(S[2 * x + 1][nt][2], S[2 * x + 1][nt][3]);
        ksv[nt] = __builtin_amdgcn_mfma_f32_16x16x32_bf16(*(bf16x8*)&kw, *(bf16x8*)&sw, ksv[nt], 0, 0, 0);
        qsv[nt] = __builtin_amdgcn_mfma_f32_16x16x32_bf16(*(bf16x8*)&qw, *(bf16x8*)&sw, qsv[nt], 0, 0, 0);
      }
    }
    __syncthreads();
    if (cidx + 1 < 144) GDN_LOAD(cidx + 1)
    __builtin_amdgcn_sched_barrier(0);
    {
      const int seg = cidx < 16 ? 0 : 1;
      const int ch = seg ? cidx - 16 : cidx;
      float eG[4], bt[4];
#pragma unroll
      for (int e = 0; e < 4; ++e) { eG[e] = __expf(Gs[fq * 4 + e]); bt[e] = Bs[fq * 4 + e]; }
      const float eGC = __expf(Gs[15]);
      uint2 tv = *(const uint2*)(Tinv + fr * 16 + fq * 4);
      uint2 pv = *(const uint2*)(Pm + fr * 16 + fq * 4);
      uint4 tw = make_uint4(tv.x, tv.y, 0u, 0u);
      uint4 pw = make_uint4(pv.x, pv.y, 0u, 0u);
      uint4 ub[2];
#pragma unroll
      for (int nt = 0; nt < 2; ++nt) {
        const int vc = wave * 32 + nt * 16 + fr;
        float rhs[4];
#pragma unroll
        for (int e = 0; e < 4; ++e) rhs[e] = bt[e] * (Vf[(fq * 4 + e) * 132 + vc] - eG[e] * ksv[nt][e]);
        uint4 rw = make_uint4(pack2(rhs[0], rhs[1]), pack2(rhs[2], rhs[3]), 0u, 0u);
        f32x4 u = __builtin_amdgcn_mfma_f32_16x16x32_bf16(*(bf16x8*)&tw, *(bf16x8*)&rw, (f32x4){0.f, 0.f, 0.f, 0.f}, 0, 0, 0);
        ub[nt] = make_uint4(pack2(u[0], u[1]), pack2(u[2], u[3]), 0u, 0u);
        f32x4 oa;
#pragma unroll
        for (int e = 0; e < 4; ++e) oa[e] = eG[e] * qsv[nt][e];
        oa = __builtin_amdgcn_mfma_f32_16x16x32_bf16(*(bf16x8*)&pw, *(bf16x8*)&ub[nt], oa, 0, 0, 0);
        if (seg == 1) {
#pragma unroll
          for (int e = 0; e < 4; ++e) {
            const int sidx = ch * 16 + fq * 4 + e;
            const int t = d == 0 ? sidx : 2047 - sidx;
            O4[((size_t)(2 + d) * NLAT + b * 2048 + t) * 512 + h * 128 + vc] = f2bf(oa[e]);
          }
        }
      }
#pragma unroll
      for (int mt = 0; mt < 8; ++mt) {
        __builtin_amdgcn_sched_barrier(0);
        uint2 kv = *(const uint2*)(KdT + (mt * 16 + fr) * 16 + fq * 4);
        uint4 kw = make_uint4(kv.x, kv.y, 0u, 0u);
#pragma unroll
        for (int nt = 0; nt < 2; ++nt) {
#pragma unroll
          for (int e = 0; e < 4; ++e) S[mt][nt][e] *= eGC;
          S[mt][nt] = __builtin_amdgcn_mfma_f32_16x16x32_bf16(*(bf16x8*)&kw, *(bf16x8*)&ub[nt], S[mt][nt], 0, 0, 0);
        }
      }
    }
    __syncthreads();
  }
#undef GDN_LOAD
}

DEV void phase_scans(const Params& p, char* smem) {
#pragma unroll 1
  for (int it = blockIdx.x; it < 512; it += gridDim.x)
    if (it & 1) rwkv_item(p, it >> 1, smem);
  __builtin_amdgcn_sched_barrier(0);
#pragma unroll 1
  for (int it = blockIdx.x; it < 512; it += gridDim.x)
    if (!(it & 1)) gdn_item(p, it >> 1, smem);
}

DEV void mixout_item(const Params& p, int it, char* smem) {
  const u16* P = (const u16*)(p.ws + OFF_BIG);
  const u16* O4 = (const u16*)p.out;
  const float* BS = (const float*)(p.ws + OFF_BSUM);
  const u16* G2T = (const u16*)(p.ws + OFF_G2T);
  u16* Y = (u16*)(p.ws + OFF_HY);
  u16* sg = (u16*)smem;
  u16* G = sg + 32 * 136;
  const int tid = threadIdx.x, lane = tid & 63, wave = tid >> 6;
  const int fr = lane & 15, fq = lane >> 4;
  const int tok0 = it * 32, tl0 = tok0 & 2047;
  const int tk = tid >> 3, part = tid & 7;
  const int row = tok0 + tk, t = tl0 + tk;
  const bool hasp = t > 0, hasn = t + 1 < 2048;
  const u16* prow = P + (size_t)row * PS1;
  {
#pragma unroll
    for (int q = 0; q < 2; ++q) {
      const int col = 1792 + part * 16 + q * 8;
      float pc[8], pp[8], pn[8], v[8];
      unpack8(*(const uint4*)(prow + col), pc);
      if (hasp) unpack8(*(const uint4*)(prow - PS1 + col), pp);
      else {
#pragma unroll
        for (int j = 0; j < 8; ++j) pp[j] = 0.f;
      }
      if (hasn) unpack8(*(const uint4*)(prow + PS1 + col), pn);
      else {
#pragma unroll
        for (int j = 0; j < 8; ++j) pn[j] = 0.f;
      }
      const float* mu = p.rw_mu + col;
#pragma unroll
      for (int j = 0; j < 8; ++j) v[j] = sigm(pc[j] + mu[j] * (0.5f * (pp[j] + pn[j]) - pc[j]));
      *(uint4*)(sg + tk * 136 + part * 16 + q * 8) = pack8(v);
    }
  }
  __syncthreads();
  {
    bf16x8 af[2][4];
#pragma unroll
    for (int mt = 0; mt < 2; ++mt)
#pragma unroll
      for (int ks = 0; ks < 4; ++ks) af[mt][ks] = *(const bf16x8*)(sg + (mt * 16 + fr) * 136 + ks * 32 + fq * 8);
#pragma unroll
    for (int nt = 0; nt < 8; ++nt) {
      const u16* bp = G2T + (size_t)(wave * 128 + nt * 16 + fr) * 128 + fq * 8;
      bf16x8 bf0 = *(const bf16x8*)(bp), bf1 = *(const bf16x8*)(bp + 32), bf2 = *(const bf16x8*)(bp + 64), bf3 = *(const bf16x8*)(bp + 96);
#pragma unroll
      for (int mt = 0; mt < 2; ++mt) {
        f32x4 a = (f32x4){0.f, 0.f, 0.f, 0.f};
        a = __builtin_amdgcn_mfma_f32_16x16x32_bf16(af[mt][0], bf0, a, 0, 0, 0);
        a = __builtin_amdgcn_mfma_f32_16x16x32_bf16(af[mt][1], bf1, a, 0, 0, 0);
        a = __builtin_amdgcn_mfma_f32_16x16x32_bf16(af[mt][2], bf2, a, 0, 0, 0);
        a = __builtin_amdgcn_mfma_f32_16x16x32_bf16(af[mt][3], bf3, a, 0, 0, 0);
#pragma unroll
        for (int e = 0; e < 4; ++e) G[(mt * 16 + fq * 4 + e) * 520 + wave * 128 + nt * 16 + fr] = f2bf(a[e]);
      }
    }
  }
  __syncthreads();
  {
    const int hd = part, c0 = hd * 64;
    const u16* of = O4 + (size_t)row * 512 + c0;
    const u16* ob = O4 + ((size_t)NLAT + row) * 512 + c0;
    const float bsum = BS[(size_t)row * 16 + hd * 2] + BS[(size_t)row * 16 + hd * 2 + 1];
    float s1 = 0.f, s2 = 0.f;
#pragma unroll
    for (int q = 0; q < 8; ++q) {
      float a[8], b8[8];
      unpack8(*(const uint4*)(of + q * 8), a);
      unpack8(*(const uint4*)(ob + q * 8), b8);
#pragma unroll
      for (int j = 0; j < 8; ++j) { const float v = a[j] + b8[j]; s1 += v; s2 += v * v; }
    }
    const float mean = s1 * (1.f / 64.f);
    const float var = fmaxf(s2 * (1.f / 64.f) - mean * mean, 0.f);
    const float rs = rsqrtf(var + 64e-5f);
#pragma unroll
    for (int q = 0; q < 8; ++q) {
      const int c = c0 + q * 8;
      float pc[8], pp[8], pn[8], gv[8], o[8], ya[8], yb[8];
      unpack8(*(const uint4*)(of + q * 8), ya);
      unpack8(*(const uint4*)(ob + q * 8), yb);
      unpack8(*(const uint4*)(prow + 1024 + c), pc);
      if (hasp) unpack8(*(const uint4*)(prow - PS1 + 1024 + c), pp);
      else {
#pragma unroll
        for (int j = 0; j < 8; ++j) pp[j] = 0.f;
      }
      if (hasn) unpack8(*(const uint4*)(prow + PS1 + 1024 + c), pn);
      else {
#pragma unroll
        for (int j = 0; j < 8; ++j) pn[j] = 0.f;
      }
      unpack8(*(const uint4*)(G + tk * 520 + c), gv);
      const float* mu = p.rw_mu + 1024 + c;
      const float* gg = p.rw_lnx_g + c;
      const float* gb = p.rw_lnx_b + c;
#pragma unroll
      for (int j = 0; j < 8; ++j) {
        const float vsh = pc[j] + mu[j] * (0.5f * (pp[j] + pn[j]) - pc[j]);
        const float yn = (ya[j] + yb[j] - mean) * rs * gg[j] + gb[j];
        o[j] = (yn + bsum * vsh) * gv[j];
      }
      *(uint4*)(Y + (size_t)row * 1024 + c) = pack8(o);
    }
  }
  {
    const int c0 = part * 64;
    const u16* of = O4 + ((size_t)2 * NLAT + row) * 512 + c0;
    const u16* ob = O4 + ((size_t)3 * NLAT + row) * 512 + c0;
    float s2 = 0.f;
#pragma unroll
    for (int q = 0; q < 8; ++q) {
      float a[8], b8[8];
      unpack8(*(const uint4*)(of + q * 8), a);
      unpack8(*(const uint4*)(ob + q * 8), b8);
#pragma unroll
      for (int j = 0; j < 8; ++j) { const float v = a[j] + b8[j]; s2 += v * v; }
    }
    s2 += __shfl_xor(s2, 1, 64);
    const float rs = rsqrtf(s2 * (1.f / 128.f) + 1e-6f);
    const u16* zr = prow + DNO + 1536 + c0;
    const float* ng = p.dn_norm_g + (part & 1) * 64;
#pragma unroll
    for (int q = 0; q < 8; ++q) {
      float z[8], r8[8], a[8], b8[8];
      unpack8(*(const uint4*)(of + q * 8), a);
      unpack8(*(const uint4*)(ob + q * 8), b8);
      unpack8(*(const uint4*)(zr + q * 8), z);
#pragma unroll
      for (int j = 0; j < 8; ++j) r8[j] = (a[j] + b8[j]) * rs * ng[q * 8 + j] * silu(z[j]);
      *(uint4*)(Y + (size_t)row * 1024 + 512 + c0 + q * 8) = pack8(r8);
    }
  }
  __syncthreads();
}

#define XB_TMO      128
#define XB_XCNT(j)  (256  + 64 * (j))
#define XB_XSUB(j)  (1280 + 64 * (j))
#define XB_XGEN(j)  (2304 + 64 * (j))
#define XB_TOP      3328
#define XB_TOPGEN   3392
#define XCD_BAR_WORDS 3456
#define XB_SPIN_CAP (1u << 20)
DEV unsigned xb_ld(unsigned* p) { return __hip_atomic_load(p, __ATOMIC_RELAXED, __HIP_MEMORY_SCOPE_AGENT); }
DEV unsigned xb_add(unsigned* p, unsigned v) { return __hip_atomic_fetch_add(p, v, __ATOMIC_RELAXED, __HIP_MEMORY_SCOPE_AGENT); }
DEV unsigned xb_xcc_id() { return (unsigned)__builtin_amdgcn_s_getreg((3 << 11) | 20) & 0xFu; }
#define XB_SPIN(cond, bar) do { unsigned _sp = 0; while (cond) { __builtin_amdgcn_s_sleep(1); \
    if ((++_sp & 255u) == 0u) { if (xb_ld(&(bar)[XB_TMO])) break; if (_sp > XB_SPIN_CAP) { atomicAdd(&(bar)[XB_TMO], 1u); break; } } } } while (0)
DEV void xcd_barrier_complete(unsigned* bar, unsigned x, unsigned& nloc, unsigned& nx) {
  const unsigned G = gridDim.x;
  unsigned sum, cnt, mine, sp = 0u;
  for (;;) {
    sum = 0u; cnt = 0u; mine = 0u;
#pragma unroll
    for (unsigned j = 0; j < 16; ++j) { const unsigned c = xb_ld(&bar[XB_XCNT(j)]); sum += c; cnt += (c > 0u) ? 1u : 0u; mine = (j == x) ? c : mine; }
    if (sum == G) break;
    __builtin_amdgcn_s_sleep(1);
    if ((++sp & 255u) == 0u) { if (xb_ld(&bar[XB_TMO])) break; if (sp > XB_SPIN_CAP) { atomicAdd(&bar[XB_TMO], 1u); break; } }
  }
  nloc = mine > 0u ? mine : 1u; nx = cnt > 0u ? cnt : 1u;
}
DEV void xcd_barrier(unsigned* bar, unsigned x, unsigned& nloc, unsigned& nx) {
  asm volatile("s_waitcnt vmcnt(0)" ::: "memory");
  __syncthreads();
  if (threadIdx.x == 0) {
    __builtin_amdgcn_s_waitcnt(0);
    if (nloc == 0u) xcd_barrier_complete(bar, x, nloc, nx);
    const unsigned old = xb_add(&bar[XB_XSUB(x)], 1u);
    const unsigned gen = old / nloc;
    if (old + 1u == (gen + 1u) * nloc) {
      __builtin_amdgcn_fence(__ATOMIC_RELEASE, "agent");
      asm volatile("s_waitcnt vmcnt(0)" ::: "memory");
      const unsigned og = xb_add(&bar[XB_TOP], 1u);
      const unsigned tg = og / nx;
      if (og + 1u == (tg + 1u) * nx) xb_add(&bar[XB_TOPGEN], 1u);
      else XB_SPIN(xb_ld(&bar[XB_TOPGEN]) == tg, bar);
      __builtin_amdgcn_fence(__ATOMIC_ACQUIRE, "agent");
      xb_add(&bar[XB_XGEN(x)], 1u);
      asm volatile("s_waitcnt vmcnt(0)" ::: "memory");
    } else {
      XB_SPIN(xb_ld(&bar[XB_XGEN(x)]) == gen, bar);
      __builtin_amdgcn_fence(__ATOMIC_ACQUIRE, "agent");
      asm volatile("s_waitcnt vmcnt(0)" ::: "memory");
    }
  }
  __syncthreads();
}

constexpr int NPHASE = 18;

__global__ void __launch_bounds__(256, 2) mega(Params p, int ph_lo, int ph_hi) {
  __shared__ __attribute__((aligned(16))) char smem[65536];
  cg::grid_group grid = cg::this_grid();
  const float* mv0 = (const float*)(p.ws + OFF_MODV);
  const float* mv1 = mv0 + 33 * 6144;
  u16* X = (u16*)(p.ws + OFF_X);
  u16* HY = (u16*)(p.ws + OFF_HY);
  u16* BIG = (u16*)(p.ws + OFF_BIG);
  unsigned* bar = (unsigned*)(p.ws + OFF_BAR);
  const unsigned xid = xb_xcc_id();
  unsigned nloc = 0u, nx = 0u;
  if (threadIdx.x == 0) (void)xb_add(&bar[XB_XCNT(xid)], 1u);
  if (ph_hi < 0) grid.sync();
#define PHASE(n, BODY) if (ph_lo <= (n) && (n) < ph_hi) { BODY; if ((n) + 1 < ph_hi) xcd_barrier(bar, xid, nloc, nx); }
  PHASE(0, phase_prep(p, smem))
  PHASE(1, phase_init(p))
  PHASE(2, gemm_phase<0>(HY, 1024, (const u16*)(p.ws + OFF_WIN0), 1024, NTOK, 2304, BIG, PS0, nullptr, smem))
  PHASE(3, phase_hyprep_rope(p, smem))
  PHASE(4, phase_conv_attn(p, smem))
  PHASE(5, gemm_phase<2>(HY, 1024, (const u16*)(p.ws + OFF_WOUT0), 1024, NTOK, 1024, X, 1024, mv0 + 2 * 1024, smem))
  PHASE(6, ln_phase<false>(p, NTOK, p.ln_g, p.ln_b, mv0, 3, 4))
  PHASE(7, gemm_phase<1>(HY, 1024, (const u16*)(p.ws + OFF_W1_0), 1024, NTOK, 4096, BIG, 4096, nullptr, smem))
  PHASE(8, gemm_phase<2>(BIG, 4096, (const u16*)(p.ws + OFF_W2_0), 4096, NTOK, 1024, X, 1024, mv0 + 5 * 1024, smem))
  PHASE(9, ln_phase<false>(p, NTOK, p.ln_g + 1024, p.ln_b + 1024, mv1, 0, 1))
  PHASE(10, gemm_phase<0>(HY, 1024, (const u16*)(p.ws + OFF_WIN1), 1024, NTOK, 4096, BIG, PS1, nullptr, smem))
  PHASE(11, phase_scans(p, smem))
  PHASE(12, for (int it = blockIdx.x; it < 2048; it += gridDim.x) mixout_item(p, it, smem))
  PHASE(13, gemm_phase<2>(HY, 1024, (const u16*)(p.ws + OFF_WOUT1), 1024, NLAT, 1024, X, 1024, mv1 + 2 * 1024, smem))
  PHASE(14, ln_phase<false>(p, NLAT, p.ln_g + 2048, p.ln_b + 2048, mv1, 3, 4))
  PHASE(15, gemm_phase<1>(HY, 1024, (const u16*)(p.ws + OFF_W1_1), 1024, NLAT, 4096, BIG, 4096, nullptr, smem))
  PHASE(16, gemm_phase<2>(BIG, 4096, (const u16*)(p.ws + OFF_W2_1), 4096, NLAT, 1024, X, 1024, mv1 + 5 * 1024, smem))
  PHASE(17, ln_phase<true>(p, NLAT, p.ln_g + 3072, p.ln_b + 3072, mv1, 0, 1))
}

extern "C" void kernel_launch(void* const* d_in, const int* in_sizes, int n_in, void* d_out, int out_size, void* d_ws,
                              size_t ws_size, hipStream_t stream) {
  static int grid_blocks = 0;
  if (!grid_blocks) {
    int dev = 0, cus = 0, per_cu = 0;
    hipGetDevice(&dev);
    hipDeviceGetAttribute(&cus, hipDeviceAttributeMultiprocessorCount, dev);
    hipOccupancyMaxActiveBlocksPerMultiprocessor(&per_cu, mega, 256, 0);
    if (per_cu > 2) per_cu = 2;
    if (per_cu < 1) per_cu = 1;
    grid_blocks = cus * per_cu;
  }
  if (ws_size < WS_NEED) fprintf(stderr, "workspace too small: %zu < %zu\n", ws_size, (size_t)WS_NEED);
  Params p{};
  const float** pp = (const float**)&p;
  for (int i = 0; i < 39; ++i) pp[i] = (const float*)d_in[i];
  p.out = (float*)d_out;
  p.ws = (char*)d_ws;
  int lo = 0, hi = NPHASE;
  void* args[] = {&p, &lo, &hi};
  hipMemsetAsync((char*)d_ws + OFF_BAR, 0, XCD_BAR_WORDS * sizeof(unsigned), stream);
  hipError_t e = hipLaunchCooperativeKernel((void*)mega, dim3(grid_blocks), dim3(256), args, 0, stream);
  if (e != hipSuccess) fprintf(stderr, "cooperative launch failed: %s (grid %d)\n", hipGetErrorString(e), grid_blocks);
}
```

Before: 8.698 ms.

## Use 512-thread blocks with 256x256 GEMM tiles and split non-GEMM phases into virtual half-blocks

The persistent cooperative megakernel now launches one 512-thread block per CU with 128KB of dynamic LDS instead of two 256-thread blocks with 64KB each. GEMM phases use the whole block to compute 256x256 tiles (8 waves, each with 8x4 MFMA accumulators), which raises operand reuse per LDS load. Non-GEMM phases treat each block as two virtual 256-thread blocks with separate LDS halves, synchronised by a custom LDS-counter barrier in place of __syncthreads. The cost is higher register pressure from the larger accumulators, fewer tiles for load balancing, and a hand-built sub-block barrier that must be correct.

Result: faster. 8.223 ms (-5.5%).

```diff
diff --git a/kernel.hip b/kernel.hip
--- a/kernel.hip
+++ b/kernel.hip
@@ -74,9 +74,32 @@
   return v;
 }
 
+extern __shared__ __attribute__((aligned(16))) char dyn_smem[];
+#define LAS __attribute__((address_space(3)))
+constexpr int HALF_LDS = 65536;
+constexpr int HS_OFF = 2 * HALF_LDS;
+constexpr int LDS_BYTES = HS_OFF + 256;
+#define VTID ((int)(threadIdx.x & 255))
+#define VHALF ((int)__builtin_amdgcn_readfirstlane((int)(threadIdx.x >> 8)))
+#define VBID ((int)(blockIdx.x * 2 + VHALF))
+#define VNB ((int)(gridDim.x * 2))
+DEV void hsync() {
+  LAS unsigned* cnt = (LAS unsigned*)(dyn_smem + HS_OFF) + VHALF * 16;
+  asm volatile("s_waitcnt vmcnt(0) lgkmcnt(0)" ::: "memory");
+  unsigned tgt = 0u;
+  if ((threadIdx.x & 63) == 0) {
+    const unsigned old = __hip_atomic_fetch_add(cnt, 1u, __ATOMIC_RELAXED, __HIP_MEMORY_SCOPE_WORKGROUP);
+    tgt = (old & ~3u) + 4u;
+  }
+  tgt = __builtin_amdgcn_readfirstlane(tgt);
+  while (__hip_atomic_load(cnt, __ATOMIC_RELAXED, __HIP_MEMORY_SCOPE_WORKGROUP) < tgt) __builtin_amdgcn_s_sleep(0);
+  asm volatile("s_waitcnt lgkmcnt(0)" ::: "memory");
+}
+#define HSYNC() hsync()
+
 DEV void transpose_tile(const float* __restrict__ src, int K, int N, int Npad, u16* __restrict__ dst, int tile,
                                u16* sm) {
-  const int tid = threadIdx.x;
+  const int tid = VTID;
   const int ntn = Npad >> 6;
   const int tk = tile / ntn, tn = tile - tk * ntn;
   const int n = tid & 63, kq = tid >> 6;
@@ -87,7 +110,7 @@
     float v = (gn < N) ? src[(size_t)(tk * 64 + k) * N + gn] : 0.f;
     sm[n * 66 + k] = f2bf(v);
   }
-  __syncthreads();
+  HSYNC();
   const int n2 = tid >> 2, q = tid & 3;
   const unsigned* s32 = (const unsigned*)sm + (n2 * 66 + q * 16) / 2;
   uint4 a, b;
@@ -96,18 +119,18 @@
   u16* d = dst + (size_t)(tn * 64 + n2) * K + tk * 64 + q * 16;
   *(uint4*)d = a;
   *(uint4*)(d + 8) = b;
-  __syncthreads();
+  HSYNC();
 }
 
 DEV void modv_item(const Params& p, int it, float* sl) {
-  const int tid = threadIdx.x;
+  const int tid = VTID;
   const int l = it / 288, rem = it % 288, cc = rem / 3, rg = rem % 3;
   for (int idx = tid; idx < 11 * 1024; idx += 256) {
     int r = rg * 11 + (idx >> 10), k = idx & 1023;
     float cv = (r < 32) ? p.c[r * 1024 + k] : p.c_ctx[k];
     sl[idx] = cv / (1.f + expf(-cv));
   }
-  __syncthreads();
+  HSYNC();
   const int cl = tid & 63, kg = tid >> 6;
   const int col = cc * 64 + cl;
   float acc[11];
@@ -120,18 +143,18 @@
 #pragma unroll
     for (int r = 0; r < 11; ++r) acc[r] += sl[r * 1024 + kg * 256 + k] * wv;
   }
-  __syncthreads();
+  HSYNC();
   float* red = sl;
 #pragma unroll
   for (int r = 0; r < 11; ++r) red[(kg * 11 + r) * 64 + cl] = acc[r];
-  __syncthreads();
+  HSYNC();
   for (int idx = tid; idx < 11 * 64; idx += 256) {
     int r = idx >> 6, c2 = idx & 63;
     float v = red[(0 * 11 + r) * 64 + c2] + red[(1 * 11 + r) * 64 + c2] + red[(2 * 11 + r) * 64 + c2] + red[(3 * 11 + r) * 64 + c2];
     int gcol = cc * 64 + c2;
     ((float*)(p.ws + OFF_MODV))[(size_t)(l * 33 + rg * 11 + r) * 6144 + gcol] = v + p.mod_b[l * 6144 + gcol];
   }
-  __syncthreads();
+  HSYNC();
 }
 
 DEV void filter_item(const Params& p, int it, float* sm) {
@@ -139,7 +162,7 @@
   const int t = it < 2048 ? it : it - 2048;
   u16* R = (u16*)(p.ws + (L == 2048 ? OFF_KR2048 : OFF_KR256));
   float* pe = sm; float* h1 = sm + 64; float* h2 = sm + 128;
-  const int tid = threadIdx.x;
+  const int tid = VTID;
   const float tn = (float)t / (float)(L - 1);
   if (tid < 33) {
     float v;
@@ -152,21 +175,21 @@
     }
     pe[tid] = v;
   }
-  __syncthreads();
+  HSYNC();
   if (tid < 64) {
     float acc = p.hy_b1[tid];
 #pragma unroll 11
     for (int i = 0; i < 33; ++i) acc += pe[i] * p.hy_w1[i * 64 + tid];
     h1[tid] = sinf(p.hy_freq[tid] * acc);
   }
-  __syncthreads();
+  HSYNC();
   if (tid < 64) {
     float acc = p.hy_b2[tid];
 #pragma unroll 16
     for (int i = 0; i < 64; ++i) acc += h1[i] * p.hy_w2[i * 64 + tid];
     h2[tid] = sinf(p.hy_freq[tid] * acc);
   }
-  __syncthreads();
+  HSYNC();
 #pragma unroll 1
   for (int q = 0; q < 4; ++q) {
     int o = tid + 256 * q;
@@ -183,14 +206,14 @@
       else R[(size_t)c * 2 * L] = 0;
     }
   }
-  __syncthreads();
+  HSYNC();
 }
 
 DEV void phase_prep(const Params& p, char* smem) {
   constexpr int T_IN0 = 16 * 36, T_OUT = 16 * 16, T_W = 16 * 64;
   constexpr int E0 = T_IN0, E1 = E0 + T_OUT, E2 = E1 + T_W, E3 = E2 + T_W, E4 = E3 + T_W, E5 = E4 + T_W,
                 E6 = E5 + T_W, E7 = E6 + T_OUT, E8 = E7 + 576, E9 = E8 + 2304, E10 = E9 + 1, E11 = E10 + 16;
-  for (int it = blockIdx.x; it < E11; it += gridDim.x) {
+  for (int it = VBID; it < E11; it += VNB) {
     if (it >= E10) transpose_tile(p.rw_g2, 128, 512, 512, (u16*)(p.ws + OFF_G2T), it - E10, (u16*)smem);
     else if (it < E0) transpose_tile(p.e_w_in, 1024, 2304, 2304, (u16*)(p.ws + OFF_WIN0), it, (u16*)smem);
     else if (it < E1) transpose_tile(p.e_w_out, 1024, 1024, 1024, (u16*)(p.ws + OFF_WOUT0), it - E0, (u16*)smem);
@@ -205,7 +228,7 @@
     else {
       float2* tab = (float2*)(p.ws + OFF_ROPE);
       for (int q = 0; q < 4; ++q) {
-        int e = threadIdx.x * 4 + q;
+        int e = VTID * 4 + q;
         int pos = e >> 4, i = e & 15;
         float inv = powf(10000.f, -(float)i / 16.f);
         float ang = (float)pos * inv;
@@ -220,7 +243,7 @@
   u16* X = (u16*)(p.ws + OFF_X);
   u16* HM = (u16*)(p.ws + OFF_HY);
   const size_t total = (size_t)NTOK * 128;
-  for (size_t i = (size_t)blockIdx.x * 256 + threadIdx.x; i < total; i += (size_t)gridDim.x * 256) {
+  for (size_t i = (size_t)VBID * 256 + VTID; i < total; i += (size_t)VNB * 256) {
     int r = (int)(i >> 7), c8 = (int)(i & 127) * 8;
     const float* src = r < NLAT ? p.x + (size_t)r * 1024 + c8 : p.ctx + (size_t)(r - NLAT) * 1024 + c8;
     float4 v0 = *(const float4*)src, v1 = *(const float4*)(src + 4);
@@ -240,44 +263,42 @@
 
 template <int EPI>
 DEV void gemm_phase(const u16* __restrict__ A, int lda, const u16* __restrict__ Bt, int K, int M, int N,
-                           u16* __restrict__ C, int ldc, const float* __restrict__ gate, char* smem) {
+                    u16* __restrict__ C, int ldc, const float* __restrict__ gate, char* smem) {
   const int tid = threadIdx.x, lane = tid & 63, wave = tid >> 6;
-  const int wm = wave >> 1, wn = wave & 1;
+  const int wm = wave >> 2, wn = wave & 3;
   const int fr = lane & 15, fq = lane >> 4;
-  const int tn = N >> 7, tiles = (M >> 7) * tn;
+  const int tn = N >> 8, tm = M >> 8, tiles = tm * tn;
   const int nk = K >> 6;
   const int drow = wave * 8 + (lane >> 3);
   const int dchunk = (lane & 7) ^ ((drow >> 1) & 7);
-  const size_t lda32 = (size_t)lda * 32, ldb32 = (size_t)K * 32;
+  const size_t lda64 = (size_t)lda * 64, ldb64 = (size_t)K * 64;
   const int sw = fr >> 1;
-  const bool xcd_order = (gridDim.x & 7) == 0 && ((M >> 7) & 63) == 0;
-  const int per_xcd = tiles >> 3;
-  const int nloc = gridDim.x >> 3;
+  const bool xcd_order = (gridDim.x & 7) == 0 && (tm & 31) == 0;
+  const int mx = tm >> 3;
   for (int it = blockIdx.x; it < tiles; it += gridDim.x) {
     int tm_i, tn_i;
     if (xcd_order) {
-      const int x = it & 7;
-      const int local = it >> 3;
-      const int mg = local / (8 * tn), r = local - mg * 8 * tn;
-      tn_i = r >> 3;
-      tm_i = x * (per_xcd / tn) + mg * 8 + (r & 7);
+      const int x = it & 7, local = it >> 3;
+      const int mg = local / (4 * tn), r = local - mg * 4 * tn;
+      tn_i = r >> 2;
+      tm_i = x * mx + mg * 4 + (r & 3);
     } else { tm_i = it / tn; tn_i = it - tm_i * tn; }
-    const int m0 = tm_i << 7, n0 = tn_i << 7;
+    const int m0 = tm_i << 8, n0 = tn_i << 8;
     const u16* ag = A + (size_t)(m0 + drow) * lda + dchunk * 8;
     const u16* bg = Bt + (size_t)(n0 + drow) * K + dchunk * 8;
-    f32x4 acc[4][4];
-#pragma unroll
-    for (int i = 0; i < 4; ++i)
+    f32x4 acc[8][4];
+#pragma unroll
+    for (int i = 0; i < 8; ++i)
 #pragma unroll
       for (int j = 0; j < 4; ++j) acc[i][j] = (f32x4){0.f, 0.f, 0.f, 0.f};
 #define G_ISSUE(KT, ST)                                                                                  \
   {                                                                                                      \
     const u16* a2 = ag + (KT)*64;                                                                        \
     const u16* b2 = bg + (KT)*64;                                                                        \
-    char* la = smem + (ST)*32768 + wave * 1024;                                                          \
+    char* la = smem + (ST)*65536 + wave * 1024;                                                          \
     _Pragma("unroll") for (int j = 0; j < 4; ++j) {                                                      \
-      __builtin_amdgcn_global_load_lds((const unsigned*)(a2 + j * lda32), (unsigned*)(la + j * 4096), 16, 0, 0);          \
-      __builtin_amdgcn_global_load_lds((const unsigned*)(b2 + j * ldb32), (unsigned*)(la + 16384 + j * 4096), 16, 0, 0);  \
+      __builtin_amdgcn_global_load_lds((const unsigned*)(a2 + j * lda64), (unsigned*)(la + j * 8192), 16, 0, 0);          \
+      __builtin_amdgcn_global_load_lds((const unsigned*)(b2 + j * ldb64), (unsigned*)(la + 32768 + j * 8192), 16, 0, 0);  \
     }                                                                                                    \
   }
     G_ISSUE(0, 0)
@@ -285,20 +306,19 @@
       asm volatile("s_waitcnt vmcnt(0)" ::: "memory");
       __syncthreads();
       if (kt + 1 < nk) G_ISSUE(kt + 1, (kt + 1) & 1)
-      const u16* As = (const u16*)(smem + (kt & 1) * 32768);
-      const u16* Bs = As + 8192;
+      const u16* As = (const u16*)(smem + (kt & 1) * 65536);
+      const u16* Bs = As + 16384;
 #pragma unroll
       for (int ks = 0; ks < 2; ++ks) {
-        bf16x8 af[4], bfr[4];
+        bf16x8 af[8], bfr[4];
         const int pos = ((ks * 4 + fq) ^ sw) * 8;
 #pragma unroll
-        for (int i = 0; i < 4; ++i) {
-          af[i] = *(const bf16x8*)(As + (wm * 64 + i * 16 + fr) * 64 + pos);
-          bfr[i] = *(const bf16x8*)(Bs + (wn * 64 + i * 16 + fr) * 64 + pos);
-        }
+        for (int i = 0; i < 8; ++i) af[i] = *(const bf16x8*)(As + (wm * 128 + i * 16 + fr) * 64 + pos);
+#pragma unroll
+        for (int j = 0; j < 4; ++j) bfr[j] = *(const bf16x8*)(Bs + (wn * 64 + j * 16 + fr) * 64 + pos);
         __builtin_amdgcn_s_setprio(1);
 #pragma unroll
-        for (int i = 0; i < 4; ++i)
+        for (int i = 0; i < 8; ++i)
 #pragma unroll
           for (int j = 0; j < 4; ++j)
             acc[i][j] = __builtin_amdgcn_mfma_f32_16x16x32_bf16(af[i], bfr[j], acc[i][j], 0, 0, 0);
@@ -306,37 +326,43 @@
       }
     }
 #undef G_ISSUE
-    __syncthreads();
     u16* Cs = (u16*)smem;
-#pragma unroll
-    for (int i = 0; i < 4; ++i)
-#pragma unroll
-      for (int j = 0; j < 4; ++j)
-#pragma unroll
-        for (int e = 0; e < 4; ++e) {
-          float v = acc[i][j][e];
-          if (EPI == 1) { v = fmaxf(v, 0.f); v = v * v; }
-          Cs[(wm * 64 + i * 16 + fq * 4 + e) * 136 + wn * 64 + j * 16 + fr] = f2bf(v);
+#pragma unroll 1
+    for (int hp = 0; hp < 2; ++hp) {
+      __syncthreads();
+      if (wm == hp) {
+#pragma unroll
+        for (int i = 0; i < 8; ++i)
+#pragma unroll
+          for (int j = 0; j < 4; ++j)
+#pragma unroll
+            for (int e = 0; e < 4; ++e) {
+              float v = acc[i][j][e];
+              if (EPI == 1) { v = fmaxf(v, 0.f); v = v * v; }
+              Cs[(i * 16 + fq * 4 + e) * 264 + wn * 64 + j * 16 + fr] = f2bf(v);
+            }
+      }
+      __syncthreads();
+#pragma unroll 2
+      for (int q = 0; q < 8; ++q) {
+        const int chunk = tid + q * 512;
+        const int row = chunk >> 5, cc = chunk & 31;
+        uint4 cv = *(const uint4*)(Cs + row * 264 + cc * 8);
+        const int grow = m0 + hp * 128 + row;
+        u16* dst = C + (size_t)grow * ldc + n0 + cc * 8;
+        if (EPI == 2) {
+          float a[8], xo[8], y[8];
+          unpack8(cv, a);
+          unpack8(*(const uint4*)dst, xo);
+          const float* gr = gate + (size_t)modrow(grow) * 6144 + n0 + cc * 8;
+          float4 g0 = *(const float4*)gr, g1 = *(const float4*)(gr + 4);
+          float gg[8] = {g0.x, g0.y, g0.z, g0.w, g1.x, g1.y, g1.z, g1.w};
+#pragma unroll
+          for (int j = 0; j < 8; ++j) y[j] = ALPHA * xo[j] + gg[j] * a[j];
+          cv = pack8(y);
         }
-    __syncthreads();
-#pragma unroll 2
-    for (int q = 0; q < 8; ++q) {
-      const int chunk = tid + q * 256;
-      const int row = chunk >> 4, cc = chunk & 15;
-      uint4 cv = *(const uint4*)(Cs + row * 136 + cc * 8);
-      u16* dst = C + (size_t)(m0 + row) * ldc + n0 + cc * 8;
-      if (EPI == 2) {
-        float a[8], xo[8], y[8];
-        unpack8(cv, a);
-        unpack8(*(const uint4*)dst, xo);
-        const float* gr = gate + (size_t)modrow(m0 + row) * 6144 + n0 + cc * 8;
-        float4 g0 = *(const float4*)gr, g1 = *(const float4*)(gr + 4);
-        float gg[8] = {g0.x, g0.y, g0.z, g0.w, g1.x, g1.y, g1.z, g1.w};
-#pragma unroll
-        for (int j = 0; j < 8; ++j) y[j] = ALPHA * xo[j] + gg[j] * a[j];
-        cv = pack8(y);
-      }
-      *(uint4*)dst = cv;
+        *(uint4*)dst = cv;
+      }
     }
     __syncthreads();
   }
@@ -347,8 +373,8 @@
                          const float* __restrict__ modl  , int shi, int sci) {
   u16* X = (u16*)(p.ws + OFF_X);
   u16* HM = (u16*)(p.ws + OFF_HY);
-  const int lane = threadIdx.x & 63;
-  const int gw = blockIdx.x * 4 + (threadIdx.x >> 6), nw = gridDim.x * 4;
+  const int lane = VTID & 63;
+  const int gw = VBID * 4 + (VTID >> 6), nw = VNB * 4;
   uint4 nx0 = make_uint4(0u, 0u, 0u, 0u), nx1 = nx0;
   if (gw < M) {
     nx0 = *(const uint4*)(X + (size_t)gw * 1024 + lane * 8);
@@ -398,7 +424,7 @@
   u16* su = (u16*)smem;
   u16* sx = su + 64 * 66;
   const u16* P = (const u16*)(p.ws + OFF_BIG);
-  const int tid = threadIdx.x;
+  const int tid = VTID;
   const int ct = it & 7, st = it >> 3;
   int b, t0, L, rowbase;
   u16 *U, *X0;
@@ -437,7 +463,7 @@
       sx[t * 66 + cq * 16 + j] = f2bf(z[0][j]);
     }
   }
-  __syncthreads();
+  HSYNC();
   {
     const int c = tid >> 2, tq = tid & 3;
     unsigned wu[8], wx[8];
@@ -452,13 +478,13 @@
     *(uint4*)(X0 + o) = make_uint4(wx[0], wx[1], wx[2], wx[3]);
     *(uint4*)(X0 + o + 8) = make_uint4(wx[4], wx[5], wx[6], wx[7]);
   }
-  __syncthreads();
+  HSYNC();
 }
 
 DEV void rope_item(const Params& p, int it) {
   u16* P = (u16*)(p.ws + OFF_BIG);
   const float2* tab = (const float2*)(p.ws + OFF_ROPE);
-  const int task = it * 256 + threadIdx.x;
+  const int task = it * 256 + VTID;
   const int row = task / 40, rem = task - row * 40;
   const int head = rem >> 2, pr = rem & 3;
   const int d0 = (pr >> 1) * 32 + (pr & 1) * 8;
@@ -481,7 +507,7 @@
 
 DEV void phase_hyprep_rope(const Params& p, char* smem) {
   constexpr int NH = 9216, NR = 10240;
-  for (int it = blockIdx.x; it < NH + NR; it += gridDim.x) {
+  for (int it = VBID; it < NH + NR; it += VNB) {
     if (it < NH) hyprep_item(p, it, smem);
     else rope_item(p, it - NH);
   }
@@ -495,12 +521,12 @@
   u16* Y = (u16*)(p.ws + OFF_HY);
   u16* Rs0 = (u16*)smem;
   u16* Rs1 = Rs0 + 2 * L + 8;
-  const int tid = threadIdx.x, lane = tid & 63, wave = tid >> 6;
+  const int tid = VTID, lane = tid & 63, wave = tid >> 6;
   for (int i = tid; i < 2 * L; i += 256) {
     Rs0[i] = R[i];
     Rs1[i] = (i + 1 < 2 * L) ? R[i + 1] : (u16)0;
   }
-  __syncthreads();
+  HSYNC();
   const int r = lane & 31, h = lane >> 5;
   const char* lanebase = (r & 1) ? (const char*)Rs1 + 2 * (8 * h - r + L - 1) : (const char*)Rs0 + 2 * (8 * h - r + L);
   const u16* Ub = U + ((size_t)c * 32 + r) * L + 8 * h;
@@ -534,7 +560,7 @@
       for (int e = 0; e < 4; ++e) Y[(size_t)(rowbase + tt + e) * 1024 + c] = f2bf(acc[i][g4 * 4 + e] * x0[e]);
     }
   }
-  __syncthreads();
+  HSYNC();
 }
 
 DEV void attn_item(const Params& p, int b, int hq, int qb, bool isctx, char* smem) {
@@ -542,7 +568,7 @@
   u16* Y = (u16*)(p.ws + OFF_HY);
   u16* Ks = (u16*)smem;
   u16* Vt = Ks + 64 * 72;
-  const int tid = threadIdx.x, lane = tid & 63, wave = tid >> 6;
+  const int tid = VTID, lane = tid & 63, wave = tid >> 6;
   const int nq = lane & 15, quad = lane >> 4;
   const int qrow = (isctx ? NLAT + b * 256 : b * 2048) + qb * 64 + wave * 16 + nq;
   const int qpos = qb * 64 + wave * 16 + nq;
@@ -566,7 +592,7 @@
       if (k0 < 0 || k0 >= 2048) continue;
       krow0 = b * 2048 + k0; masked = true;
     } else { krow0 = NLAT + b * 256 + (ti - nloc) * 64; masked = false; }
-    __syncthreads();
+    HSYNC();
     {
       const int key = tid >> 2, part = tid & 3;
       const u16* kp = P + (size_t)(krow0 + key) * PS0 + kcol + part * 16;
@@ -582,7 +608,7 @@
         Vt[(part * 16 + 2 * j + 1) * 72 + key] = (u16)(vw[j] >> 16);
       }
     }
-    __syncthreads();
+    HSYNC();
     f32x4 s[4];
 #pragma unroll
     for (int n = 0; n < 4; ++n) {
@@ -649,15 +675,24 @@
     w.y = pack2(oacc[n][2] * inv, oacc[n][3] * inv);
     *(uint2*)(yo + n * 16) = w;
   }
-  __syncthreads();
+  HSYNC();
 }
 
 DEV void phase_conv_attn(const Params& p, char* smem) {
   constexpr int N0 = 1024, N1 = N0 + 512, N2 = N1 + 8192, N3 = N2 + 1024;
-  for (int it = blockIdx.x; it < N3; it += gridDim.x) {
-    if (it < N0) conv_item<2048, 8>(p, it >> 1, it & 1, smem);
-    else if (it < N1) conv_item<256, 2>(p, it - N0, 0, smem);
-    else if (it < N2) { int a = it - N1; attn_item(p, a >> 8, (a >> 5) & 7, a & 31, false, smem); }
+#pragma unroll 1
+  for (int it = VBID; it < N0; it += VNB) conv_item<2048, 8>(p, it >> 1, it & 1, smem);
+  __builtin_amdgcn_sched_barrier(0);
+#pragma unroll 1
+  for (int it = VBID; it < N3; it += VNB) {
+    if (it < N0) continue;
+    if (it < N1) conv_item<256, 2>(p, it - N0, 0, smem);
+  }
+  __builtin_amdgcn_sched_barrier(0);
+#pragma unroll 1
+  for (int it = VBID; it < N3; it += VNB) {
+    if (it < N1) continue;
+    if (it < N2) { int a = it - N1; attn_item(p, a >> 8, (a >> 5) & 7, a & 31, false, smem); }
     else { int a = it - N2; attn_item(p, a >> 5, (a >> 2) & 7, a & 3, true, smem); }
   }
 }
@@ -671,7 +706,7 @@
   const u16* P = (const u16*)(p.ws + OFF_BIG);
   u16* O4 = (u16*)p.out;
   float* BS = (float*)(p.ws + OFF_BSUM);
-  const int tid0 = threadIdx.x;
+  const int tid0 = VTID;
   const int wp0 = tid0 >> 7;
   const int cid = ri * 2 + wp0;
   const int b = cid >> 4, d = (cid >> 3) & 1, h = cid & 7;
@@ -783,7 +818,7 @@
         } else *(uint4*)(AD + o) = pack8(v);
       }
     }
-    __syncthreads();
+    HSYNC();
     if (cidx + 1 < 144) RW_LOAD(cidx + 1)
     {
       const u16* IN = wi == 0 ? TW : AD;
@@ -803,7 +838,7 @@
         }
       }
     }
-    __syncthreads();
+    HSYNC();
     {
       const int c = lane;
       float cum = 0.f;
@@ -858,7 +893,7 @@
         }
       }
     }
-    __syncthreads();
+    HSYNC();
     __builtin_amdgcn_sched_barrier(0);
     {
       f32x4 XabT = (f32x4){0.f, 0.f, 0.f, 0.f}, XakT = XabT, XrbT = XabT, XrkT = XabT;
@@ -975,7 +1010,7 @@
         }
       }
     }
-    __syncthreads();
+    HSYNC();
   }
 #undef RW_LOAD
 }
@@ -983,7 +1018,7 @@
 DEV void gdn_item(const Params& p, int gi, char* smem) {
   const u16* P = (const u16*)(p.ws + OFF_BIG);
   u16* O4 = (u16*)p.out;
-  const int tid0 = threadIdx.x;
+  const int tid0 = VTID;
   const int b = gi >> 3, d = (gi >> 2) & 1, h = gi & 3;
   constexpr int BUFB = 23424;
   f32x4 S[8][2];
@@ -1078,7 +1113,7 @@
       for (int o = 1; o < 16; o <<= 1) { float n = __shfl_up(g, o, 16); if (fr >= o) g += n; }
       if (lane < 16) { Gs[lane] = g; Bs[lane] = sigm(gpre1); }
     }
-    __syncthreads();
+    HSYNC();
     if (wave == 0) {
       f32x4 kk = (f32x4){0.f, 0.f, 0.f, 0.f};
 #pragma unroll
@@ -1172,7 +1207,7 @@
         qsv[nt] = __builtin_amdgcn_mfma_f32_16x16x32_bf16(*(bf16x8*)&qw, *(bf16x8*)&sw, qsv[nt], 0, 0, 0);
       }
     }
-    __syncthreads();
+    HSYNC();
     if (cidx + 1 < 144) GDN_LOAD(cidx + 1)
     __builtin_amdgcn_sched_barrier(0);
     {
@@ -1222,18 +1257,18 @@
         }
       }
     }
-    __syncthreads();
+    HSYNC();
   }
 #undef GDN_LOAD
 }
 
 DEV void phase_scans(const Params& p, char* smem) {
 #pragma unroll 1
-  for (int it = blockIdx.x; it < 512; it += gridDim.x)
+  for (int it = VBID; it < 512; it += VNB)
     if (it & 1) rwkv_item(p, it >> 1, smem);
   __builtin_amdgcn_sched_barrier(0);
 #pragma unroll 1
-  for (int it = blockIdx.x; it < 512; it += gridDim.x)
+  for (int it = VBID; it < 512; it += VNB)
     if (!(it & 1)) gdn_item(p, it >> 1, smem);
 }
 
@@ -1245,7 +1280,7 @@
   u16* Y = (u16*)(p.ws + OFF_HY);
   u16* sg = (u16*)smem;
   u16* G = sg + 32 * 136;
-  const int tid = threadIdx.x, lane = tid & 63, wave = tid >> 6;
+  const int tid = VTID, lane = tid & 63, wave = tid >> 6;
   const int fr = lane & 15, fq = lane >> 4;
   const int tok0 = it * 32, tl0 = tok0 & 2047;
   const int tk = tid >> 3, part = tid & 7;
@@ -1274,7 +1309,7 @@
       *(uint4*)(sg + tk * 136 + part * 16 + q * 8) = pack8(v);
     }
   }
-  __syncthreads();
+  HSYNC();
   {
     bf16x8 af[2][4];
 #pragma unroll
@@ -1297,7 +1332,7 @@
       }
     }
   }
-  __syncthreads();
+  HSYNC();
   {
     const int hd = part, c0 = hd * 64;
     const u16* of = O4 + (size_t)row * 512 + c0;
@@ -1373,7 +1408,7 @@
       *(uint4*)(Y + (size_t)row * 1024 + 512 + c0 + q * 8) = pack8(r8);
     }
   }
-  __syncthreads();
+  HSYNC();
 }
 
 #define XB_TMO      128
@@ -1402,12 +1437,15 @@
   }
   nloc = mine > 0u ? mine : 1u; nx = cnt > 0u ? cnt : 1u;
 }
-DEV void xcd_barrier(unsigned* bar, unsigned x, unsigned& nloc, unsigned& nx) {
+DEV void xcd_barrier(unsigned* bar) {
   asm volatile("s_waitcnt vmcnt(0)" ::: "memory");
   __syncthreads();
   if (threadIdx.x == 0) {
     __builtin_amdgcn_s_waitcnt(0);
-    if (nloc == 0u) xcd_barrier_complete(bar, x, nloc, nx);
+    const unsigned x = xb_xcc_id();
+    volatile LAS unsigned* st = (volatile LAS unsigned*)(dyn_smem + HS_OFF + 128);
+    unsigned nloc = st[0], nx = st[1];
+    if (nloc == 0u) { xcd_barrier_complete(bar, x, nloc, nx); st[0] = nloc; st[1] = nx; }
     const unsigned old = xb_add(&bar[XB_XSUB(x)], 1u);
     const unsigned gen = old / nloc;
     if (old + 1u == (gen + 1u) * nloc) {
@@ -1431,8 +1469,10 @@
 
 constexpr int NPHASE = 18;
 
-__global__ void __launch_bounds__(256, 2) mega(Params p, int ph_lo, int ph_hi) {
-  __shared__ __attribute__((aligned(16))) char smem[65536];
+__global__ void __launch_bounds__(512, 2) mega(Params p, int ph_lo, int ph_hi) {
+  char* smem = dyn_smem + VHALF * HALF_LDS;
+  if ((threadIdx.x & 255) == 0) *((LAS unsigned*)(dyn_smem + HS_OFF) + (threadIdx.x >> 8) * 16) = 0u;
+  __syncthreads();
   cg::grid_group grid = cg::this_grid();
   const float* mv0 = (const float*)(p.ws + OFF_MODV);
   const float* mv1 = mv0 + 33 * 6144;
@@ -1440,28 +1480,30 @@
   u16* HY = (u16*)(p.ws + OFF_HY);
   u16* BIG = (u16*)(p.ws + OFF_BIG);
   unsigned* bar = (unsigned*)(p.ws + OFF_BAR);
-  const unsigned xid = xb_xcc_id();
-  unsigned nloc = 0u, nx = 0u;
-  if (threadIdx.x == 0) (void)xb_add(&bar[XB_XCNT(xid)], 1u);
+  if (threadIdx.x == 0) {
+    volatile LAS unsigned* st = (volatile LAS unsigned*)(dyn_smem + HS_OFF + 128);
+    st[0] = 0u; st[1] = 0u;
+    (void)xb_add(&bar[XB_XCNT(xb_xcc_id())], 1u);
+  }
   if (ph_hi < 0) grid.sync();
-#define PHASE(n, BODY) if (ph_lo <= (n) && (n) < ph_hi) { BODY; if ((n) + 1 < ph_hi) xcd_barrier(bar, xid, nloc, nx); }
+#define PHASE(n, BODY) if (ph_lo <= (n) && (n) < ph_hi) { BODY; if ((n) + 1 < ph_hi) xcd_barrier(bar); }
   PHASE(0, phase_prep(p, smem))
   PHASE(1, phase_init(p))
-  PHASE(2, gemm_phase<0>(HY, 1024, (const u16*)(p.ws + OFF_WIN0), 1024, NTOK, 2304, BIG, PS0, nullptr, smem))
+  PHASE(2, gemm_phase<0>(HY, 1024, (const u16*)(p.ws + OFF_WIN0), 1024, NTOK, 2304, BIG, PS0, nullptr, dyn_smem))
   PHASE(3, phase_hyprep_rope(p, smem))
   PHASE(4, phase_conv_attn(p, smem))
-  PHASE(5, gemm_phase<2>(HY, 1024, (const u16*)(p.ws + OFF_WOUT0), 1024, NTOK, 1024, X, 1024, mv0 + 2 * 1024, smem))
+  PHASE(5, gemm_phase<2>(HY, 1024, (const u16*)(p.ws + OFF_WOUT0), 1024, NTOK, 1024, X, 1024, mv0 + 2 * 1024, dyn_smem))
   PHASE(6, ln_phase<false>(p, NTOK, p.ln_g, p.ln_b, mv0, 3, 4))
-  PHASE(7, gemm_phase<1>(HY, 1024, (const u16*)(p.ws + OFF_W1_0), 1024, NTOK, 4096, BIG, 4096, nullptr, smem))
-  PHASE(8, gemm_phase<2>(BIG, 4096, (const u16*)(p.ws + OFF_W2_0), 4096, NTOK, 1024, X, 1024, mv0 + 5 * 1024, smem))
+  PHASE(7, gemm_phase<1>(HY, 1024, (const u16*)(p.ws + OFF_W1_0), 1024, NTOK, 4096, BIG, 4096, nullptr, dyn_smem))
+  PHASE(8, gemm_phase<2>(BIG, 4096, (const u16*)(p.ws + OFF_W2_0), 4096, NTOK, 1024, X, 1024, mv0 + 5 * 1024, dyn_smem))
   PHASE(9, ln_phase<false>(p, NTOK, p.ln_g + 1024, p.ln_b + 1024, mv1, 0, 1))
-  PHASE(10, gemm_phase<0>(HY, 1024, (const u16*)(p.ws + OFF_WIN1), 1024, NTOK, 4096, BIG, PS1, nullptr, smem))
+  PHASE(10, gemm_phase<0>(HY, 1024, (const u16*)(p.ws + OFF_WIN1), 1024, NTOK, 4096, BIG, PS1, nullptr, dyn_smem))
   PHASE(11, phase_scans(p, smem))
-  PHASE(12, for (int it = blockIdx.x; it < 2048; it += gridDim.x) mixout_item(p, it, smem))
-  PHASE(13, gemm_phase<2>(HY, 1024, (const u16*)(p.ws + OFF_WOUT1), 1024, NLAT, 1024, X, 1024, mv1 + 2 * 1024, smem))
+  PHASE(12, for (int it = VBID; it < 2048; it += VNB) mixout_item(p, it, smem))
+  PHASE(13, gemm_phase<2>(HY, 1024, (const u16*)(p.ws + OFF_WOUT1), 1024, NLAT, 1024, X, 1024, mv1 + 2 * 1024, dyn_smem))
   PHASE(14, ln_phase<false>(p, NLAT, p.ln_g + 2048, p.ln_b + 2048, mv1, 3, 4))
-  PHASE(15, gemm_phase<1>(HY, 1024, (const u16*)(p.ws + OFF_W1_1), 1024, NLAT, 4096, BIG, 4096, nullptr, smem))
-  PHASE(16, gemm_phase<2>(BIG, 4096, (const u16*)(p.ws + OFF_W2_1), 4096, NLAT, 1024, X, 1024, mv1 + 5 * 1024, smem))
+  PHASE(15, gemm_phase<1>(HY, 1024, (const u16*)(p.ws + OFF_W1_1), 1024, NLAT, 4096, BIG, 4096, nullptr, dyn_smem))
+  PHASE(16, gemm_phase<2>(BIG, 4096, (const u16*)(p.ws + OFF_W2_1), 4096, NLAT, 1024, X, 1024, mv1 + 5 * 1024, dyn_smem))
   PHASE(17, ln_phase<true>(p, NLAT, p.ln_g + 3072, p.ln_b + 3072, mv1, 0, 1))
 }
 
@@ -1472,8 +1514,9 @@
     int dev = 0, cus = 0, per_cu = 0;
     hipGetDevice(&dev);
     hipDeviceGetAttribute(&cus, hipDeviceAttributeMultiprocessorCount, dev);
-    hipOccupancyMaxActiveBlocksPerMultiprocessor(&per_cu, mega, 256, 0);
-    if (per_cu > 2) per_cu = 2;
+    hipFuncSetAttribute((const void*)mega, hipFuncAttributeMaxDynamicSharedMemorySize, LDS_BYTES);
+    hipOccupancyMaxActiveBlocksPerMultiprocessor(&per_cu, mega, 512, LDS_BYTES);
+    if (per_cu > 1) per_cu = 1;
     if (per_cu < 1) per_cu = 1;
     grid_blocks = cus * per_cu;
   }
@@ -1486,6 +1529,6 @@
   int lo = 0, hi = NPHASE;
   void* args[] = {&p, &lo, &hi};
   hipMemsetAsync((char*)d_ws + OFF_BAR, 0, XCD_BAR_WORDS * sizeof(unsigned), stream);
-  hipError_t e = hipLaunchCooperativeKernel((void*)mega, dim3(grid_blocks), dim3(256), args, 0, stream);
+  hipError_t e = hipLaunchCooperativeKernel((void*)mega, dim3(grid_blocks), dim3(512), args, LDS_BYTES, stream);
   if (e != hipSuccess) fprintf(stderr, "cooperative launch failed: %s (grid %d)\n", hipGetErrorString(e), grid_blocks);
 }
```
